# Kernel optimization log

Hardware: AMD Instinct MI355X
Metric: run time of the kernel (lower is better)

The kernel has to match this reference:

```python
"""One inference step of a gated-parallel hybrid decoder (MLA + RWKV-7 time mixing, squared-ReLU MLP).

Layer (x DEPTH): h = RMSNorm(x); one combined projection h @ w_in whose columns are split into
  [MLA q-latent | MLA kv-latent | MLA rotary key | RWKV r,k,v,w-lora,a-lora,g-lora | gate_mla | gate_rwkv];
  branch A = multi-head latent attention (compressed latent c_kv + shared decoupled rotary key),
  branch B = RWKV-7 time mixing (token shift, data-dependent decay, vector-valued delta-rule state);
  each branch is projected to D_MODEL, merged as sigmoid(gate_mla)*A + sigmoid(gate_rwkv)*B, then w_out;
  x += merged; x += relu(RMSNorm(x) @ w_up)^2 @ w_down.  Final RMSNorm.
16 learned meta tokens are prepended to every prompt (positions 0..15) and dropped from y_prompt.

Inputs:
  x_prompt (BATCH, SEQ, D_MODEL), x_sample (DEC_BATCH, DEC_SEQ, D_MODEL)
  cache_kv (DEPTH, N_POOL, PAGE_SIZE, KV_LORA+QK_ROPE): paged MLA rows [normed latent | roped key]
  page_table (DEC_BATCH, PAST_LEN//PAGE_SIZE) int32
  state_wkv (DEPTH, DEC_BATCH, RWKV_HEADS, HEAD_SIZE, HEAD_SIZE): RWKV matrix state [value, key]
  state_shift (DEC_BATCH leading, DEPTH first) (DEPTH, DEC_BATCH, RWKV_COLS): last projected RWKV row
Returns the tuple:
  (y_prompt (BATCH, SEQ, D_MODEL),
   y_sample (DEC_BATCH, DEC_SEQ, D_MODEL),
   kv_prompt (DEPTH, BATCH, N_META+SEQ, KV_WIDTH),
   wkv_prompt (DEPTH, BATCH, RWKV_HEADS, HEAD_SIZE, HEAD_SIZE),
   shift_prompt (DEPTH, BATCH, RWKV_COLS),
   kv_sample (DEPTH, DEC_BATCH, DEC_SEQ, KV_WIDTH),
   wkv_sample (DEPTH, DEC_BATCH, RWKV_HEADS, HEAD_SIZE, HEAD_SIZE),
   shift_sample (DEPTH, DEC_BATCH, RWKV_COLS))
"""
import math, functools
import jax, jax.numpy as jnp
from jax import lax

D_MODEL = 1024
BATCH = 8
SEQ = 2048
DEPTH = 1
DEC_BATCH = 128
DEC_SEQ = 1
PAST_LEN = 8192
PAGE_SIZE = 128

N_META = 16
MLA_HEADS = 8
QK_NOPE = 64
QK_ROPE = 32
V_DIM = 64
Q_LORA = 384
KV_LORA = 256
KV_WIDTH = KV_LORA + QK_ROPE
ROPE_BASE = 10000.0
Q_BLOCK = 128
SM_SCALE = (QK_NOPE + QK_ROPE) ** -0.5
RWKV_HEADS = 8
HEAD_SIZE = 64
RWKV_WIDTH = RWKV_HEADS * HEAD_SIZE
W_LORA = 64
A_LORA = 64
G_LORA = 128
RWKV_COLS = 3 * RWKV_WIDTH + W_LORA + A_LORA + G_LORA
RWKV_SPLITS = [RWKV_WIDTH, 2 * RWKV_WIDTH, 3 * RWKV_WIDTH, 3 * RWKV_WIDTH + W_LORA, 3 * RWKV_WIDTH + W_LORA + A_LORA]
GN_EPS = 64e-5
MLA_COLS = Q_LORA + KV_LORA + QK_ROPE
IN_COLS = MLA_COLS + RWKV_COLS + 2 * D_MODEL
IN_SPLITS = [Q_LORA, Q_LORA + KV_LORA, MLA_COLS, MLA_COLS + RWKV_COLS]
D_FF = 4 * D_MODEL
NORM_EPS = 1e-6
NEG_INF = -1e30


def rms_norm(x, g):
    xf = x.astype(jnp.float32)
    y = xf * lax.rsqrt(jnp.mean(xf * xf, axis=-1, keepdims=True) + NORM_EPS)
    return (y * g.astype(jnp.float32)).astype(x.dtype)


def rope_angles(pos):
    inv = ROPE_BASE ** (-jnp.arange(0, QK_ROPE, 2, dtype=jnp.float32) / QK_ROPE)
    ang = pos.astype(jnp.float32)[:, None] * inv[None, :]
    return jnp.cos(ang), jnp.sin(ang)


def apply_rope(x, cos, sin):
    xf = x.astype(jnp.float32)
    x1, x2 = xf[..., :QK_ROPE // 2], xf[..., QK_ROPE // 2:]
    return jnp.concatenate([x1 * cos - x2 * sin, x1 * sin + x2 * cos], axis=-1).astype(x.dtype)


def project_inputs(h, lw, pos):
    '''h (B,T,D) -> q_nope (B,T,H,NOPE), q_rope (B,T,H,ROPE), kv_rows (B,T,KV_WIDTH), rwkv cols, gate cols.'''
    B, T = h.shape[:2]
    z = h @ lw['w_in']
    q_in, kv_in, kr_in, rw_cols, gate_in = jnp.split(z, IN_SPLITS, axis=-1)
    cos, sin = rope_angles(pos)
    q = (rms_norm(q_in, lw['g_q']) @ lw['w_uq']).reshape(B, T, MLA_HEADS, QK_NOPE + QK_ROPE)
    q_nope = q[..., :QK_NOPE]
    q_rope = apply_rope(q[..., QK_NOPE:], cos[:, None, :], sin[:, None, :])
    kv_rows = jnp.concatenate([rms_norm(kv_in, lw['g_kv']), apply_rope(kr_in, cos, sin)], axis=-1)
    return q_nope, q_rope, kv_rows, rw_cols, gate_in


def mla_attend_prompt(q_nope, q_rope, kv_rows, lw):
    '''Causal MLA over the prompt in 128-query blocks with explicit per-head keys/values. -> (B,T,H,V) f32.'''
    f32 = jnp.float32
    B, T = kv_rows.shape[:2]
    c_kv = kv_rows[..., :KV_LORA].astype(f32)
    k_rope = kv_rows[..., KV_LORA:].astype(f32)
    k_nope = jnp.einsum('btc,chn->bthn', c_kv, lw['w_uk'].astype(f32).reshape(KV_LORA, MLA_HEADS, QK_NOPE))
    v = jnp.einsum('btc,chv->bthv', c_kv, lw['w_uv'].astype(f32).reshape(KV_LORA, MLA_HEADS, V_DIM))
    nb = -(-T // Q_BLOCK)
    tp = nb * Q_BLOCK

    def to_blocks(t):
        t = jnp.pad(t.astype(f32), [(0, 0), (0, tp - T)] + [(0, 0)] * (t.ndim - 2))
        return jnp.moveaxis(t.reshape((B, nb, Q_BLOCK) + t.shape[2:]), 1, 0)

    k_pos = jnp.arange(T)

    def one_block(args):
        qn, qr, i = args
        q_pos = i * Q_BLOCK + jnp.arange(Q_BLOCK)
        s = (jnp.einsum('bqhn,bkhn->bhqk', qn, k_nope) + jnp.einsum('bqhr,bkr->bhqk', qr, k_rope)) * SM_SCALE
        s = jnp.where(k_pos[None, :] <= q_pos[:, None], s, NEG_INF)
        return jnp.einsum('bhqk,bkhv->bqhv', jax.nn.softmax(s, axis=-1), v)

    o = lax.map(one_block, (to_blocks(q_nope), to_blocks(q_rope), jnp.arange(nb)))
    return jnp.moveaxis(o, 0, 1).reshape(B, tp, MLA_HEADS, V_DIM)[:, :T]


def softmax_merge(carry, s, vals):
    '''Online-softmax update. s (B,H,Q,K) f32, vals (B,K,C).'''
    m, l, acc = carry
    m_new = jnp.maximum(m, s.max(axis=-1))
    alpha = jnp.exp(m - m_new)
    p = jnp.exp(s - m_new[..., None])
    l = l * alpha + p.sum(axis=-1)
    acc = acc * alpha[..., None] + jnp.einsum('bhqk,bkc->bhqc', p, vals)
    return (m_new, l, acc)


def mla_attend_sample(q_nope, q_rope, kv_rows, lw, cache_kv, page_table):
    '''MLA for new tokens in absorbed latent form: past read page by page through page_table, then the
    new tokens causally among themselves. -> (Bd,S,H,V) f32.'''
    f32 = jnp.float32
    Bd, S = kv_rows.shape[:2]
    w_uk = lw['w_uk'].astype(f32).reshape(KV_LORA, MLA_HEADS, QK_NOPE)
    w_uv = lw['w_uv'].astype(f32).reshape(KV_LORA, MLA_HEADS, V_DIM)
    q_lat = jnp.einsum('bqhn,chn->bqhc', q_nope.astype(f32), w_uk)
    qf = jnp.concatenate([q_lat, q_rope.astype(f32)], axis=-1) * SM_SCALE

    def page_step(carry, pages):
        rows = cache_kv[pages].astype(f32)
        s = jnp.einsum('bqhc,bkc->bhqk', qf, rows)
        return softmax_merge(carry, s, rows[..., :KV_LORA]), None

    init = (jnp.full((Bd, MLA_HEADS, S), NEG_INF, f32),
            jnp.zeros((Bd, MLA_HEADS, S), f32),
            jnp.zeros((Bd, MLA_HEADS, S, KV_LORA), f32))
    carry, _ = lax.scan(page_step, init, page_table.T)
    kvn = kv_rows.astype(f32)
    s = jnp.einsum('bqhc,bkc->bhqk', qf, kvn)
    s = jnp.where(jnp.tril(jnp.ones((S, S), bool)), s, NEG_INF)
    m, l, acc = softmax_merge(carry, s, kvn[..., :KV_LORA])
    o_lat = acc / l[..., None]
    return jnp.einsum('bhqc,chv->bqhv', o_lat, w_uv)


def wkv_scan(S0, r, w, k, v, a, b):
    '''RWKV-7 per-token state update S = S diag(w) + (S a) b^T + v k^T ; y = S r.  inputs (B,T,H,N).'''
    def step(S, inp):
        r_t, w_t, k_t, v_t, a_t, b_t = inp
        sa = jnp.einsum('bhvk,bhk->bhv', S, a_t)
        S = S * w_t[:, :, None, :] + sa[..., None] * b_t[:, :, None, :] + v_t[..., None] * k_t[:, :, None, :]
        return S, jnp.einsum('bhvk,bhk->bhv', S, r_t)
    xs = (jnp.swapaxes(r, 0, 1), jnp.swapaxes(w, 0, 1), jnp.swapaxes(k, 0, 1),
          jnp.swapaxes(v, 0, 1), jnp.swapaxes(a, 0, 1), jnp.swapaxes(b, 0, 1))
    S, y = lax.scan(step, S0, xs)
    return S, jnp.swapaxes(y, 0, 1)


def rwkv_branch(cols, shift0, wkv0, lw):
    '''cols (B,T,RWKV_COLS) projected rows; shift0 (B,RWKV_COLS) previous projected row. -> (B,T,RWKV_WIDTH) f32, state.'''
    f32 = jnp.float32
    B, T = cols.shape[:2]
    c = cols.astype(f32)
    prev = jnp.concatenate([shift0[:, None].astype(f32), c[:, :-1]], axis=1)
    z = c + (prev - c) * lw['mu_shift'].astype(f32)
    r, k, v, w_in, a_in, g_in = jnp.split(z, RWKV_SPLITS, axis=-1)
    w_log = lw['w0'].astype(f32) + jnp.tanh(w_in) @ lw['w2'].astype(f32)
    decay = jnp.exp(-jnp.exp(-jax.nn.softplus(-w_log) - 0.5))
    a = jax.nn.sigmoid(lw['a0'].astype(f32) + a_in @ lw['a2'].astype(f32))
    g = jax.nn.sigmoid(g_in) @ lw['g2'].astype(f32)
    hs = (RWKV_HEADS, HEAD_SIZE)
    r, k, v, decay, a = [t.reshape(B, T, RWKV_HEADS, HEAD_SIZE) for t in (r, k, v, decay, a)]
    kk = k * lw['k_k'].astype(f32).reshape(hs)
    kk = kk / jnp.maximum(jnp.sqrt(jnp.sum(kk * kk, axis=-1, keepdims=True)), 1e-12)
    k = k * (1.0 + (a - 1.0) * lw['k_a'].astype(f32).reshape(hs))
    S, y = wkv_scan(wkv0.astype(f32), r, decay, k, v, -kk, kk * a)
    mu = jnp.mean(y, axis=-1, keepdims=True)
    var = jnp.mean(jnp.square(y - mu), axis=-1, keepdims=True)
    y = (y - mu) * lax.rsqrt(var + GN_EPS) * lw['ln_w'].astype(f32).reshape(hs) + lw['ln_b'].astype(f32).reshape(hs)
    y = y + jnp.sum(r * k * lw['r_k'].astype(f32), axis=-1, keepdims=True) * v
    return y.reshape(B, T, RWKV_WIDTH) * g, S


def hybrid_layer(x, pos, attend, wkv0, shift0, lw):
    B, T = x.shape[:2]
    h = rms_norm(x, lw['g_mix'])
    q_nope, q_rope, kv_rows, rw_cols, gate_in = project_inputs(h, lw, pos)
    o_mla = attend(q_nope, q_rope, kv_rows, lw).reshape(B, T, MLA_HEADS * V_DIM).astype(x.dtype) @ lw['w_o_mla']
    o_rwkv, wkv_new = rwkv_branch(rw_cols, shift0, wkv0, lw)
    o_rwkv = o_rwkv.astype(x.dtype) @ lw['w_o_rwkv']
    g_mla, g_rwkv = jnp.split(jax.nn.sigmoid(gate_in), 2, axis=-1)
    x = x + (g_mla * o_mla + g_rwkv * o_rwkv) @ lw['w_out']
    h2 = rms_norm(x, lw['g_ffn'])
    x = x + jnp.square(jax.nn.relu(h2 @ lw['w_up'])) @ lw['w_down']
    return x, kv_rows, wkv_new, rw_cols[:, -1]


def setup_inputs(seed: int = 0) -> dict:
    key = jax.random.key(seed)
    keys = iter(jax.random.split(key, 48))

    def nrm(shape, scale):
        return scale * jax.random.normal(next(keys), shape, jnp.float32)

    def gain(shape):
        return 1.0 + nrm(shape, 0.02)

    L = DEPTH
    n_pages = PAST_LEN // PAGE_SIZE
    n_used = DEC_BATCH * n_pages
    n_pool = (n_used * 5) // 4
    x_prompt = nrm((BATCH, SEQ, D_MODEL), 1.0)
    x_sample = nrm((DEC_BATCH, DEC_SEQ, D_MODEL), 1.0)
    cache_kv = nrm((L, n_pool, PAGE_SIZE, KV_WIDTH), 1.0)
    page_table = jax.random.permutation(next(keys), n_pool)[:n_used].reshape(DEC_BATCH, n_pages).astype(jnp.int32)
    state_wkv = nrm((L, DEC_BATCH, RWKV_HEADS, HEAD_SIZE, HEAD_SIZE), 0.5)
    state_shift = nrm((L, DEC_BATCH, RWKV_COLS), 1.0)
    return {
        'x_prompt': x_prompt,
        'x_sample': x_sample,
        'cache_kv': cache_kv,
        'page_table': page_table,
        'state_wkv': state_wkv,
        'state_shift': state_shift,
        'meta_tokens': nrm((N_META, D_MODEL), 1.0),
        'g_final': gain((D_MODEL,)),
        'g_mix': gain((L, D_MODEL)),
        'w_in': nrm((L, D_MODEL, IN_COLS), D_MODEL ** -0.5),
        'g_q': gain((L, Q_LORA)),
        'w_uq': nrm((L, Q_LORA, MLA_HEADS * (QK_NOPE + QK_ROPE)), Q_LORA ** -0.5),
        'g_kv': gain((L, KV_LORA)),
        'w_uk': nrm((L, KV_LORA, MLA_HEADS * QK_NOPE), KV_LORA ** -0.5),
        'w_uv': nrm((L, KV_LORA, MLA_HEADS * V_DIM), KV_LORA ** -0.5),
        'w_o_mla': nrm((L, MLA_HEADS * V_DIM, D_MODEL), (MLA_HEADS * V_DIM) ** -0.5),
        'mu_shift': jax.random.uniform(next(keys), (L, RWKV_COLS), jnp.float32),
        'w0': -3.0 + nrm((L, RWKV_WIDTH), 1.0),
        'w2': nrm((L, W_LORA, RWKV_WIDTH), 0.5 * W_LORA ** -0.5),
        'a0': nrm((L, RWKV_WIDTH), 0.3),
        'a2': nrm((L, A_LORA, RWKV_WIDTH), 0.5 * A_LORA ** -0.5),
        'g2': nrm((L, G_LORA, RWKV_WIDTH), G_LORA ** -0.5),
        'k_k': 0.85 + nrm((L, RWKV_WIDTH), 0.02),
        'k_a': 1.0 + nrm((L, RWKV_WIDTH), 0.02),
        'r_k': nrm((L, RWKV_HEADS, HEAD_SIZE), 0.1),
        'ln_w': gain((L, RWKV_WIDTH)),
        'ln_b': nrm((L, RWKV_WIDTH), 0.02),
        'w_o_rwkv': nrm((L, RWKV_WIDTH, D_MODEL), RWKV_WIDTH ** -0.5),
        'w_out': nrm((L, D_MODEL, D_MODEL), D_MODEL ** -0.5),
        'g_ffn': gain((L, D_MODEL)),
        'w_up': nrm((L, D_MODEL, D_FF), D_MODEL ** -0.5),
        'w_down': nrm((L, D_FF, D_MODEL), D_FF ** -0.5),
    }


def reference(x_prompt, x_sample, cache_kv, page_table, state_wkv, state_shift, meta_tokens, g_final,
              g_mix, w_in, g_q, w_uq, g_kv, w_uk, w_uv, w_o_mla, mu_shift, w0, w2, a0, a2, g2,
              k_k, k_a, r_k, ln_w, ln_b, w_o_rwkv, w_out, g_ffn, w_up, w_down):
    b_p = x_prompt.shape[0]
    s_s = x_sample.shape[1]
    meta = jnp.broadcast_to(meta_tokens[None].astype(x_prompt.dtype), (b_p, N_META, D_MODEL))
    xp = jnp.concatenate([meta, x_prompt], axis=1)
    xs = x_sample
    pos_p = jnp.arange(xp.shape[1])
    pos_s = PAST_LEN + jnp.arange(s_s)
    wkv_zero = jnp.zeros((b_p, RWKV_HEADS, HEAD_SIZE, HEAD_SIZE), jnp.float32)
    shift_zero = jnp.zeros((b_p, RWKV_COLS), jnp.float32)
    kv_p, wkv_p, sh_p, kv_s, wkv_s, sh_s = [], [], [], [], [], []
    for layer in range(DEPTH):
        lw = dict(g_mix=g_mix[layer], w_in=w_in[layer], g_q=g_q[layer], w_uq=w_uq[layer], g_kv=g_kv[layer],
                  w_uk=w_uk[layer], w_uv=w_uv[layer], w_o_mla=w_o_mla[layer], mu_shift=mu_shift[layer],
                  w0=w0[layer], w2=w2[layer], a0=a0[layer], a2=a2[layer], g2=g2[layer], k_k=k_k[layer],
                  k_a=k_a[layer], r_k=r_k[layer], ln_w=ln_w[layer], ln_b=ln_b[layer],
                  w_o_rwkv=w_o_rwkv[layer], w_out=w_out[layer], g_ffn=g_ffn[layer], w_up=w_up[layer],
                  w_down=w_down[layer])
        xp, kv, wkv, sh = hybrid_layer(xp, pos_p, mla_attend_prompt, wkv_zero, shift_zero, lw)
        kv_p.append(kv)
        wkv_p.append(wkv)
        sh_p.append(sh)
        attend_s = functools.partial(mla_attend_sample, cache_kv=cache_kv[layer], page_table=page_table)
        xs, kv, wkv, sh = hybrid_layer(xs, pos_s, attend_s, state_wkv[layer], state_shift[layer], lw)
        kv_s.append(kv)
        wkv_s.append(wkv)
        sh_s.append(sh)
    y_prompt = rms_norm(xp, g_final)[:, N_META:]
    y_sample = rms_norm(xs, g_final)
    return (y_prompt, y_sample,
            jnp.stack(kv_p).astype(cache_kv.dtype),
            jnp.stack(wkv_p).astype(state_wkv.dtype),
            jnp.stack(sh_p).astype(state_shift.dtype),
            jnp.stack(kv_s).astype(cache_kv.dtype),
            jnp.stack(wkv_s).astype(state_wkv.dtype),
            jnp.stack(sh_s).astype(state_shift.dtype))
```

## Files before the change

kernel.hip:

```cpp
#include <hip/hip_runtime.h>
#include <cstdio>
#include <cstdint>
#define LAS __attribute__((address_space(3)))
#define MK_LAUNCHES 1
namespace pg8 {
#define PG8_LAS __attribute__((address_space(3)))
typedef unsigned short bf16_t;
typedef short bf16x8 __attribute__((ext_vector_type(8)));
typedef float f32x4 __attribute__((ext_vector_type(4)));
typedef unsigned u32x4 __attribute__((ext_vector_type(4)));
constexpr int BM = 256, BK = 64, HALF = 128, HTB = HALF * BK * 2  , STAGE_BYTES = 8 * HTB, NXCD = 8, WGM = 8;

__host__ __device__ __forceinline__ int lds_byte(int r, int c) { const int st = (r >> 4) * 2 + (c >> 5), rr = r & 15, cc = c & 31, ob = rr * 64 + cc * 2; return st * 1024 + (ob ^ (((ob >> 9) & 1) << 5)); }
__host__ __device__ __forceinline__ void stage_rc(int b, int& R, int& C) { const int st = b / 1024, sb = b % 1024, swz = sb ^ (((sb >> 9) & 1) << 5); R = (st >> 1) * 16 + swz / 64; C = (st & 1) * 32 + (swz % 64) / 2; }
__host__ __device__ __forceinline__ int perm32(int rho) { const int n = rho >> 4, i = rho & 15; return 8 * (i >> 2) + 4 * n + (i & 3); }

struct Unit { int pm, pn; };
struct Gemm { const bf16_t* A; const bf16_t* Bt; int M, N, K; };

struct StaticOrder {
    int nM, nN, nwg, G, c;
    __host__ __device__ void init(int M, int N, int G_, int c_) { nM = M / BM; nN = N / BM; nwg = nM * nN; G = G_; c = c_; }
    __host__ __device__ bool next(int i, Unit& u) const {
        const long L = (long)i * G + c; if (L >= nwg) return false;
        int wgid = (int)L; { const int q = nwg / NXCD, r = nwg % NXCD, xcd = wgid % NXCD, off = wgid / NXCD; wgid = (xcd < r ? xcd * (q + 1) : r * (q + 1) + (xcd - r) * q) + off; }
        const int nig = WGM * nN, gid = wgid / nig, fm = gid * WGM, gsz = (nM - fm) < WGM ? (nM - fm) : WGM;
        u.pm = fm + ((wgid % nig) % gsz); u.pn = (wgid % nig) / gsz; return true;
    }
    __device__ __forceinline__ void a_ready(const Unit&) const {}
    __device__ __forceinline__ void done(const Unit&) const {}
};


template <class Epi, class Sched, bool ALIGN_EPI = false, bool SP2 = false>
__device__ __forceinline__ void gemm_phase(PG8_LAS unsigned char* lds, const Gemm g, const Sched& S, const Epi& E) {
    const int tid = threadIdx.x, wid = __builtin_amdgcn_readfirstlane(tid >> 6), lane = tid & 63, wr = wid >> 2, wc = wid & 3, fr = lane & 15, fq = lane >> 4;
    const int K = g.K, nt = K / BK;
    unsigned voffA[2], voffB[2];
#pragma unroll
    for (int i = 0; i < 2; ++i) { int R, C; stage_rc(tid * 16 + i * 8192, R, C); const int Rb = Epi::PERM ? ((R & ~31) + perm32(R & 31)) : R;
        voffA[i] = (unsigned)(R * K + C) * 2u; voffB[i] = (unsigned)(Rb * K + C) * 2u; }
    const size_t kstep = (size_t)(BK * 2);
    const size_t hstep = (size_t)HALF * K * 2;
    const size_t tstep = 2 * hstep;
    const unsigned ldsw = (unsigned)wid * 1024u;
    const int aoff = lds_byte(wr * 64 + fr, fq * 8), boff = lds_byte(wc * 32 + fr, fq * 8);
#define PG8_SA(b, h) (((b) * 2 + (h)) * HTB)
#define PG8_SB(b, h) ((4 + (b) * 2 + (h)) * HTB)
#define PG8_STAGE(bufoff, gbase, voff) do { _Pragma("unroll") for (int _i = 0; _i < 2; ++_i) \
        __builtin_amdgcn_global_load_lds((const unsigned*)((const char*)(gbase) + (voff)[_i]), (PG8_LAS unsigned*)(lds + (bufoff) + ldsw + _i * 8192), 16, 0, 0); } while (0)
#define PG8_LDA(dst, b, h) do { _Pragma("unroll") for (int m = 0; m < 4; ++m) _Pragma("unroll") for (int k = 0; k < 2; ++k) dst[m][k] = *(const PG8_LAS bf16x8*)(lds + PG8_SA(b, h) + aoff + m * 2048 + k * 1024); } while (0)
#define PG8_LDB(dst, b, h) do { _Pragma("unroll") for (int n = 0; n < 2; ++n) _Pragma("unroll") for (int k = 0; k < 2; ++k) dst[n][k] = *(const PG8_LAS bf16x8*)(lds + PG8_SB(b, h) + boff + n * 2048 + k * 1024); } while (0)
#define PG8_MMA(ai, bj, At, Bt) do { __builtin_amdgcn_s_setprio(1); _Pragma("unroll") for (int m = 0; m < 4; ++m) _Pragma("unroll") for (int n = 0; n < 2; ++n) _Pragma("unroll") for (int k = 0; k < 2; ++k) \
        acc[ai][bj][m][n] = __builtin_amdgcn_mfma_f32_16x16x32_bf16(Bt[n][k], At[m][k], acc[ai][bj][m][n], 0, 0, 0); __builtin_amdgcn_s_setprio(0); } while (0)
#define PG8_WAIT_V(n) asm volatile("s_waitcnt vmcnt(" #n ")" ::: "memory")
#define PG8_WAIT_L(n) asm volatile("s_waitcnt lgkmcnt(" #n ")" ::: "memory")
#define PG8_BAR __builtin_amdgcn_s_barrier()
#define PG8_SCHED __builtin_amdgcn_sched_barrier(0)
    Unit cur, nxt; int ui = 0;
    if (!S.next(0, cur)) return;
    f32x4 acc[2][2][4][2];
#pragma unroll
    for (int a = 0; a < 2; ++a)
#pragma unroll
        for (int b = 0; b < 2; ++b)
#pragma unroll
            for (int m = 0; m < 4; ++m)
#pragma unroll
                for (int n = 0; n < 2; ++n) acc[a][b][m][n] = (f32x4){0.f, 0.f, 0.f, 0.f};
    bf16x8 At[4][2], B0[2][2], B1[2][2];
    const char* cA = (const char*)g.A + (size_t)cur.pm * tstep; const char* cB = (const char*)g.Bt + (size_t)cur.pn * tstep;
    S.a_ready(cur);
    if constexpr (SP2) {
        PG8_STAGE(PG8_SB(0, 0), cB, voffB); PG8_STAGE(PG8_SB(0, 1), cB + hstep, voffB); PG8_STAGE(PG8_SA(0, 0), cA, voffA); PG8_STAGE(PG8_SA(0, 1), cA + hstep, voffA);
        if (wr == 1) PG8_BAR;
        PG8_WAIT_V(2); PG8_BAR;
        PG8_STAGE(PG8_SB(1, 0), cB + kstep, voffB); PG8_STAGE(PG8_SA(1, 0), cA + kstep, voffA); PG8_STAGE(PG8_SB(1, 1), cB + hstep + kstep, voffB);
        PG8_WAIT_V(6); PG8_BAR;
    } else {
        PG8_STAGE(PG8_SB(0, 0), cB, voffB); PG8_STAGE(PG8_SA(0, 0), cA, voffA); PG8_STAGE(PG8_SB(0, 1), cB + hstep, voffB); PG8_STAGE(PG8_SA(0, 1), cA + hstep, voffA);
        if (wr == 1) PG8_BAR;
        PG8_WAIT_V(4); PG8_BAR;
        PG8_STAGE(PG8_SB(1, 0), cB + kstep, voffB); PG8_STAGE(PG8_SA(1, 0), cA + kstep, voffA); PG8_STAGE(PG8_SB(1, 1), cB + hstep + kstep, voffB);
        PG8_WAIT_V(6); PG8_BAR;
    }
    for (;;) {
        const bool has_next = S.next(ui + 1, nxt);
        const char* nA = has_next ? (const char*)g.A + (size_t)nxt.pm * tstep : cA; const char* nB = has_next ? (const char*)g.Bt + (size_t)nxt.pn * tstep : cB;
_Pragma("nounroll")
        for (int t = 0; t < nt; t += 2) {
            const bool last = (t == nt - 2);
            const char* a1 = cA + (size_t)(t + 1) * kstep;
            const char* a2 = last ? nA : cA + (size_t)(t + 2) * kstep; const char* b2 = last ? nB : cB + (size_t)(t + 2) * kstep;
            const char* a3 = a2 + kstep; const char* b3 = b2 + kstep;
            if (last && has_next) S.a_ready(nxt);
            if constexpr (SP2) {
            PG8_LDB(B0, 0, 0); PG8_LDB(B1, 0, 1); PG8_SCHED; PG8_LDA(At, 0, 0); PG8_STAGE(PG8_SA(1, 1), a1 + hstep, voffA);
            PG8_WAIT_V(8); PG8_WAIT_L(0); PG8_BAR; PG8_MMA(0, 0, At, B0); PG8_MMA(0, 1, At, B1); PG8_BAR; PG8_SCHED;
            PG8_LDA(At, 0, 1); PG8_STAGE(PG8_SB(0, 0), b2, voffB); PG8_STAGE(PG8_SB(0, 1), b2 + hstep, voffB); PG8_STAGE(PG8_SA(0, 0), a2, voffA);
            PG8_WAIT_V(8); PG8_WAIT_L(0); PG8_BAR; PG8_MMA(1, 0, At, B0); PG8_MMA(1, 1, At, B1); PG8_BAR; PG8_SCHED;
            PG8_LDB(B0, 1, 0); PG8_LDB(B1, 1, 1); PG8_SCHED; PG8_LDA(At, 1, 0); PG8_STAGE(PG8_SA(0, 1), a2 + hstep, voffA);
            PG8_WAIT_V(8); PG8_WAIT_L(0); PG8_BAR; PG8_MMA(0, 0, At, B0); PG8_MMA(0, 1, At, B1); PG8_BAR; PG8_SCHED;
            PG8_LDA(At, 1, 1); PG8_STAGE(PG8_SB(1, 0), b3, voffB); PG8_STAGE(PG8_SB(1, 1), b3 + hstep, voffB); PG8_STAGE(PG8_SA(1, 0), a3, voffA);
            PG8_WAIT_V(8); PG8_WAIT_L(0); PG8_BAR; PG8_MMA(1, 0, At, B0); PG8_MMA(1, 1, At, B1); PG8_BAR; PG8_SCHED;
            } else {
            PG8_LDB(B0, 0, 0); PG8_SCHED; PG8_LDA(At, 0, 0); PG8_STAGE(PG8_SA(1, 1), a1 + hstep, voffA);
            PG8_WAIT_L(8); PG8_BAR; PG8_WAIT_L(0); PG8_MMA(0, 0, At, B0); PG8_BAR; PG8_SCHED;
            PG8_LDB(B1, 0, 1); PG8_STAGE(PG8_SB(0, 0), b2, voffB);
            PG8_BAR; PG8_WAIT_L(0); PG8_MMA(0, 1, At, B1); PG8_BAR;
            PG8_LDA(At, 0, 1); PG8_STAGE(PG8_SA(0, 0), a2, voffA);
            PG8_BAR; PG8_WAIT_L(0); PG8_MMA(1, 0, At, B0); PG8_BAR; PG8_SCHED;
            PG8_STAGE(PG8_SB(0, 1), b2 + hstep, voffB);
            PG8_WAIT_V(6); PG8_BAR; PG8_MMA(1, 1, At, B1); PG8_BAR;
            PG8_LDB(B0, 1, 0); PG8_SCHED; PG8_LDA(At, 1, 0); PG8_STAGE(PG8_SA(0, 1), a2 + hstep, voffA);
            PG8_WAIT_L(8); PG8_BAR; PG8_WAIT_L(0); PG8_MMA(0, 0, At, B0); PG8_BAR; PG8_SCHED;
            PG8_LDB(B1, 1, 1); PG8_STAGE(PG8_SB(1, 0), b3, voffB);
            PG8_BAR; PG8_WAIT_L(0); PG8_MMA(0, 1, At, B1); PG8_BAR;
            PG8_LDA(At, 1, 1); PG8_STAGE(PG8_SA(1, 0), a3, voffA);
            PG8_BAR; PG8_WAIT_L(0); PG8_MMA(1, 0, At, B0); PG8_BAR; PG8_SCHED;
            PG8_STAGE(PG8_SB(1, 1), b3 + hstep, voffB);
            PG8_WAIT_V(6); PG8_BAR; PG8_MMA(1, 1, At, B1); PG8_BAR;
            }
        }
        if constexpr (ALIGN_EPI) { if (wr == 0) PG8_BAR; }
        if constexpr (!Epi::AFTER_DRAIN) { E(acc, cur, wr, wc, fr, fq); S.done(cur); }
        if (!has_next) break;
#pragma unroll
        for (int a = 0; a < 2; ++a)
#pragma unroll
            for (int b = 0; b < 2; ++b)
#pragma unroll
                for (int m = 0; m < 4; ++m)
#pragma unroll
                    for (int n = 0; n < 2; ++n) acc[a][b][m][n] = (f32x4){0.f, 0.f, 0.f, 0.f};
        cur = nxt; cA = nA; cB = nB; ++ui;
        if constexpr (ALIGN_EPI) { if (wr == 1) PG8_BAR; }
    }
    PG8_WAIT_V(0);
    if constexpr (!ALIGN_EPI) { if (wr == 0) PG8_BAR; }
    PG8_BAR;
    if constexpr (Epi::AFTER_DRAIN) { E.fused(acc, cur, wr, wc, fr, fq, lds, wid, lane); S.done(cur); }
#undef PG8_SA
#undef PG8_SB
#undef PG8_STAGE
#undef PG8_LDA
#undef PG8_LDB
#undef PG8_MMA
#undef PG8_WAIT_V
#undef PG8_WAIT_L
#undef PG8_BAR
#undef PG8_SCHED
}
}
#define GAS __attribute__((address_space(1)))
#define XB_TMO      128
#define XB_XCNT(j)  (256  + 64 * (j))
#define XB_XSUB(j)  (1280 + 64 * (j))
#define XB_XGEN(j)  (2304 + 64 * (j))
#define XB_TOP      3328
#define XB_TOPGEN   3392
#define XCD_BAR_WORDS 3456
#define XB_SPIN_CAP (1u << 18)

__device__ __forceinline__ unsigned xb_ld(unsigned* p)              { return __hip_atomic_load(p, __ATOMIC_RELAXED, __HIP_MEMORY_SCOPE_AGENT); }
__device__ __forceinline__ unsigned xb_add(unsigned* p, unsigned v) { return __hip_atomic_fetch_add(p, v, __ATOMIC_RELAXED, __HIP_MEMORY_SCOPE_AGENT); }
__device__ __forceinline__ unsigned xb_xcc_id() { return (unsigned)__builtin_amdgcn_s_getreg((3 << 11) | 20) & 0xFu; }
#define XB_SPIN(cond, bar) do { unsigned _sp = 0; while (cond) { __builtin_amdgcn_s_sleep(1); \
    if ((++_sp & 255u) == 0u) { if (xb_ld(&(bar)[XB_TMO])) break; if (_sp > XB_SPIN_CAP) { atomicAdd(&(bar)[XB_TMO], 1u); break; } } } } while (0)

struct XcdBarrier {
    unsigned* bar; unsigned x;
    volatile LAS unsigned* st;
};

__device__ __forceinline__ XcdBarrier xcd_barrier_post(unsigned* bar, volatile LAS unsigned* st) {
    XcdBarrier b; b.bar = bar; b.x = xb_xcc_id(); b.st = st;
    if (threadIdx.x == 0) (void)xb_add(&bar[XB_XCNT(b.x)], 1u);
    return b;
}
__device__ __forceinline__ void xcd_barrier_complete(unsigned* bar, unsigned x, unsigned& nloc, unsigned& nx) {
    const unsigned G = gridDim.x * gridDim.y * gridDim.z;
    unsigned sum, cnt, mine, sp = 0u;
    for (;;) {
        sum = 0u; cnt = 0u; mine = 0u;
#pragma unroll
        for (unsigned j = 0; j < 16; ++j) { const unsigned c = xb_ld(&bar[XB_XCNT(j)]); sum += c; cnt += (c > 0u) ? 1u : 0u; mine = (j == x) ? c : mine; }
        if (sum == G) break;
        __builtin_amdgcn_s_sleep(1);
        if ((++sp & 255u) == 0u) { if (xb_ld(&bar[XB_TMO])) break; if (sp > XB_SPIN_CAP) { atomicAdd(&bar[XB_TMO], 1u); break; } }
    }
    nloc = mine > 0u ? mine : 1u; nx = cnt > 0u ? cnt : 1u;
}

__device__ __forceinline__ void xcd_barrier(const XcdBarrier& b) {
    asm volatile("s_waitcnt vmcnt(0)" ::: "memory");
    __syncthreads();
    if (threadIdx.x == 0) {
        unsigned* bar = b.bar;
        __builtin_amdgcn_s_waitcnt(0);
        unsigned nloc = b.st[0], nx = b.st[1];
        if (nloc == 0u) { xcd_barrier_complete(bar, b.x, nloc, nx); b.st[0] = nloc; b.st[1] = nx; }
        const unsigned old = xb_add(&bar[XB_XSUB(b.x)], 1u);
        const unsigned gen = old / nloc;
        if (old + 1u == (gen + 1u) * nloc) {
            __builtin_amdgcn_fence(__ATOMIC_RELEASE, "agent");
            asm volatile("s_waitcnt vmcnt(0)" ::: "memory");
            const unsigned og = xb_add(&bar[XB_TOP], 1u);
            const unsigned tg = og / nx;
            if (og + 1u == (tg + 1u) * nx) xb_add(&bar[XB_TOPGEN], 1u);
            else XB_SPIN(xb_ld(&bar[XB_TOPGEN]) == tg, bar);
            __builtin_amdgcn_fence(__ATOMIC_ACQUIRE, "agent");
            xb_add(&bar[XB_XGEN(b.x)], 1u);
            asm volatile("s_waitcnt vmcnt(0)" ::: "memory");
        } else {
            XB_SPIN(xb_ld(&bar[XB_XGEN(b.x)]) == gen, bar);
            __builtin_amdgcn_fence(__ATOMIC_ACQUIRE, "agent");
            asm volatile("s_waitcnt vmcnt(0)" ::: "memory");
        }
    }
    __syncthreads();
}

using pg8::bf16_t; using pg8::bf16x8; using pg8::f32x4; using pg8::Unit;
typedef float f32x16 __attribute__((ext_vector_type(16)));
typedef float f32x2_t __attribute__((ext_vector_type(2)));
typedef __bf16 bf16x2_t __attribute__((ext_vector_type(2)));
typedef unsigned u32x2 __attribute__((ext_vector_type(2)));
typedef unsigned u32x4 __attribute__((ext_vector_type(4)));

constexpr int DM = 1024, NBATCH = 8, SEQ = 2048, NMETA = 16, TPOS = 2064, DECB = 128, PASTLEN = 8192, PAGESZ = 128, NPAGES = 64;
constexpr int NHEAD = 8, QLORA = 384, KVLORA = 256, KVW = 288;
constexpr int RWW = 512, RWCOLS = 1792, INCOLS = 4512, INPAD = 4608, DFF = 4096;
constexpr int MMAIN = 16384, ROW_META = 16384, ROW_SAMP = 16400, ROW_PAD = 16528, MROWS = 16640;
constexpr int KPITCH = 2112;
constexpr int ROPE_SAMP = 2064;
constexpr float NORM_EPS = 1e-6f, GN_EPS = 64e-5f;
constexpr float QSCALE = 0.10206207261596577f * 1.4426950408889634f;
constexpr int NTHREADS = 512, NWAVES = 8;
constexpr int LDS_RING = 131072, LDS_MISC = LDS_RING, LDS_BYTES = LDS_RING + 1024;

constexpr size_t al256(size_t x) { return (x + 255) & ~(size_t)255; }
constexpr size_t WS_CTL   = 0;
constexpr size_t WS_SSQ1  = 65536;
constexpr size_t WS_SSQ2  = WS_SSQ1 + al256((size_t)MROWS * 4);
constexpr size_t WS_ZERO_END = WS_SSQ2 + al256((size_t)MROWS * 4);
constexpr size_t WS_WIN   = al256(WS_ZERO_END);
constexpr size_t WS_WUQ   = WS_WIN   + (size_t)INPAD * DM * 2;
constexpr size_t WS_WQABS = WS_WUQ   + (size_t)768 * 384 * 2;
constexpr size_t WS_WKV   = WS_WQABS + (size_t)2048 * 384 * 2;
constexpr size_t WS_WLORA = WS_WKV   + (size_t)1024 * 256 * 2;
constexpr size_t WS_WOM   = WS_WLORA + (size_t)1536 * 256 * 2;
constexpr size_t WS_WOR   = WS_WOM   + (size_t)1024 * 512 * 2;
constexpr size_t WS_WOUT  = WS_WOR   + (size_t)1024 * 512 * 2;
constexpr size_t WS_WUP   = WS_WOUT  + (size_t)1024 * 1024 * 2;
constexpr size_t WS_WDN   = WS_WUP   + (size_t)4096 * 1024 * 2;
constexpr size_t WS_ROPE  = WS_WDN   + (size_t)1024 * 4096 * 2;
constexpr size_t WS_XB    = al256(WS_ROPE + (size_t)2065 * 32 * 4);
constexpr size_t WS_ZS    = WS_XB    + (size_t)MROWS * 1024 * 2;
constexpr size_t WS_RW    = WS_ZS    + (size_t)MROWS * 768 * 4;
constexpr size_t WS_GATE  = WS_RW    + (size_t)MROWS * 1792 * 4;
constexpr size_t WS_QN    = WS_GATE  + (size_t)MROWS * 2048 * 2;
constexpr size_t WS_CKV   = WS_QN    + (size_t)MROWS * 384 * 2;
constexpr size_t WS_LIN   = WS_CKV   + (size_t)MROWS * 256 * 2;
constexpr size_t WS_ZR    = WS_LIN   + (size_t)MROWS * 256 * 2;
constexpr size_t WS_ZK    = WS_ZR    + (size_t)MROWS * 512 * 4;
constexpr size_t WS_ZV    = WS_ZK    + (size_t)MROWS * 512 * 4;
constexpr size_t WS_KKN   = WS_ZV    + (size_t)MROWS * 512 * 4;
constexpr size_t WS_DEC   = WS_KKN   + (size_t)MROWS * 512 * 4;
constexpr size_t WS_K2    = WS_DEC   + (size_t)MROWS * 512 * 4;
constexpr size_t WS_B2    = WS_K2    + (size_t)MROWS * 512 * 4;
constexpr size_t WS_Y     = WS_B2    + (size_t)MROWS * 512 * 4;
constexpr size_t WS_GB    = WS_Y     + (size_t)MROWS * 512 * 4;
constexpr size_t WS_KN    = WS_GB    + (size_t)MROWS * 512 * 2;
constexpr size_t WS_KR    = WS_KN    + (size_t)NBATCH * KPITCH * 512 * 2;
constexpr size_t WS_VT    = WS_KR    + (size_t)NBATCH * KPITCH * 32 * 2;
constexpr size_t WS_Q     = WS_VT    + (size_t)NBATCH * 512 * KPITCH * 2;
constexpr size_t WS_QF    = WS_Q     + (size_t)MROWS * 768 * 2;
constexpr size_t WS_PART  = al256(WS_QF + (size_t)DECB * 8 * 288 * 2);
constexpr size_t WS_O     = al256(WS_PART + (size_t)1024 * 8 * 260 * 4);
constexpr size_t WS_ORW   = WS_O     + (size_t)MROWS * 512 * 2;
constexpr size_t WS_MRG   = WS_ORW   + (size_t)MROWS * 512 * 2;
constexpr size_t WS_X1    = WS_MRG   + (size_t)MROWS * 1024 * 2;
constexpr size_t WS_X1B   = WS_X1    + (size_t)MROWS * 1024 * 4;
constexpr size_t WS_ACT   = WS_X1B   + (size_t)MROWS * 1024 * 2;
constexpr size_t WS_X2    = WS_ACT   + (size_t)MROWS * 4096 * 2;
constexpr size_t WS_END   = WS_X2    + (size_t)MROWS * 1024 * 4;

constexpr size_t OUT_YP  = 0;
constexpr size_t OUT_YS  = OUT_YP  + (size_t)NBATCH * SEQ * DM;
constexpr size_t OUT_KVP = OUT_YS  + (size_t)DECB * DM;
constexpr size_t OUT_WKVP= OUT_KVP + (size_t)NBATCH * TPOS * KVW;
constexpr size_t OUT_SHP = OUT_WKVP+ (size_t)NBATCH * 8 * 64 * 64;
constexpr size_t OUT_KVS = OUT_SHP + (size_t)NBATCH * RWCOLS;
constexpr size_t OUT_WKVS= OUT_KVS + (size_t)DECB * KVW;
constexpr size_t OUT_SHS = OUT_WKVS+ (size_t)DECB * 8 * 64 * 64;
constexpr size_t OUT_END = OUT_SHS + (size_t)DECB * RWCOLS;

enum { I_XP = 0, I_XS, I_CACHE, I_PT, I_SWKV, I_SSHIFT, I_META, I_GFINAL, I_GMIX, I_WIN, I_GQ, I_WUQ, I_GKV, I_WUK, I_WUV, I_WOM, I_MU, I_W0, I_W2, I_A0, I_A2, I_G2,
       I_KK, I_KA, I_RK, I_LNW, I_LNB, I_WOR, I_WOUT, I_GFFN, I_WUP, I_WDN, N_IN };

struct Args { const void* in[N_IN]; float* out; unsigned char* ws; int ph_lo, ph_hi; };
#define INF(i) ((const float*)A.in[i])
#define WSP(T, off) ((T*)(A.ws + (off)))

__device__ __forceinline__ unsigned pk_bf16(float lo, float hi) { f32x2_t v = {lo, hi}; bf16x2_t b = __builtin_convertvector(v, bf16x2_t); return __builtin_bit_cast(unsigned, b); }
__device__ __forceinline__ bf16_t f2bf(float f) { return (bf16_t)(pk_bf16(f, 0.f) & 0xffffu); }
__device__ __forceinline__ float bf2f(bf16_t b) { return __uint_as_float((unsigned)b << 16); }
__device__ __forceinline__ u32x2 pk4(f32x4 v) { u32x2 r; r.x = pk_bf16(v[0], v[1]); r.y = pk_bf16(v[2], v[3]); return r; }
__device__ __forceinline__ float sigmoidf_(float x) { return __builtin_amdgcn_rcpf(1.0f + __expf(-x)); }
__device__ __forceinline__ float wave_sum(float v) {
#pragma unroll
    for (int o = 1; o < 64; o <<= 1) v += __shfl_xor(v, o);
    return v;
}
__device__ __forceinline__ float dpp_f(float x, const int ctrl_sel) {
    int xi = __builtin_bit_cast(int, x), r;
    if (ctrl_sel == 0) r = __builtin_amdgcn_update_dpp(0, xi, 0xB1, 0xF, 0xF, true);
    else if (ctrl_sel == 1) r = __builtin_amdgcn_update_dpp(0, xi, 0x4E, 0xF, 0xF, true);
    else if (ctrl_sel == 2) r = __builtin_amdgcn_update_dpp(0, xi, 0x141, 0xF, 0xF, true);
    else r = __builtin_amdgcn_update_dpp(0, xi, 0x140, 0xF, 0xF, true);
    return __builtin_bit_cast(float, r);
}
__device__ __forceinline__ float row16_sum(float x) { x += dpp_f(x, 0); x += dpp_f(x, 1); x += dpp_f(x, 2); x += dpp_f(x, 3); return x; }

struct XSrc { const float* xp; const float* meta; const float* xs; };
__device__ __forceinline__ const float* xrow_ptr(const XSrc& X, int row) {
    if (row < MMAIN) return X.xp + (size_t)row * DM;
    if (row < ROW_SAMP) return X.meta + (size_t)(row - ROW_META) * DM;
    if (row < ROW_PAD) return X.xs + (size_t)(row - ROW_SAMP) * DM;
    return nullptr;
}
__device__ __forceinline__ int rope_idx(int row) {
    if (row < MMAIN) return NMETA + (row & (SEQ - 1));
    if (row < ROW_SAMP) return row - ROW_META;
    if (row < ROW_PAD) return ROPE_SAMP;
    return 0;
}

__device__ __forceinline__ int win_cmap(int n) {
    if (n < 256) return 384 + n;
    if (n < 640) return n - 256;
    if (n < 672) return n;
    if (n < 768) return -1;
    return n - 96;
}
struct TJob { const float* src; int ldsrc; const float* kscale; bf16_t* dst; int ldd; int N, K; int mode; };
__device__ __forceinline__ void transpose_tile(const TJob& J, int tile, LAS float* scr) {
    const int ntk = J.K >> 6, tn = tile / ntk, tk = tile - tn * ntk, tid = threadIdx.x;
    {
        const int n_l = tid & 63, k0 = tid >> 6, n = tn * 64 + n_l, c = J.mode ? win_cmap(n) : n;
#pragma unroll
        for (int i = 0; i < 8; ++i) {
            const int k_l = k0 + 8 * i, k = tk * 64 + k_l;
            float v = 0.f;
            if (c >= 0) { v = J.src[(size_t)k * J.ldsrc + c]; if (J.kscale) v *= J.kscale[k]; }
            scr[k_l * 65 + n_l] = v;
        }
    }
    __syncthreads();
    {
        const int k_l = tid & 63, n0 = tid >> 6;
#pragma unroll
        for (int i = 0; i < 8; ++i) {
            const int n_l = n0 + 8 * i;
            J.dst[(size_t)(tn * 64 + n_l) * J.ldd + tk * 64 + k_l] = f2bf(scr[k_l * 65 + n_l]);
        }
    }
    __syncthreads();
}
constexpr int NJOBS = 12;
__device__ __forceinline__ TJob get_job(const Args& A, int j) {
    TJob J; J.kscale = nullptr; J.mode = 0;
    switch (j) {
    case 0:  J.src = INF(I_WIN);  J.ldsrc = INCOLS; J.kscale = INF(I_GMIX); J.dst = WSP(bf16_t, WS_WIN); J.ldd = 1024; J.N = INPAD; J.K = 1024; J.mode = 1; break;
    case 1:  J.src = INF(I_WUQ);  J.ldsrc = 768;  J.kscale = INF(I_GQ); J.dst = WSP(bf16_t, WS_WUQ); J.ldd = 384; J.N = 768; J.K = 384; break;
    case 2:  J.src = INF(I_WUK);  J.ldsrc = 512;  J.dst = WSP(bf16_t, WS_WKV); J.ldd = 256; J.N = 512; J.K = 256; break;
    case 3:  J.src = INF(I_WUV);  J.ldsrc = 512;  J.dst = WSP(bf16_t, WS_WKV) + (size_t)512 * 256; J.ldd = 256; J.N = 512; J.K = 256; break;
    case 4:  J.src = INF(I_W2);   J.ldsrc = 512;  J.dst = WSP(bf16_t, WS_WLORA); J.ldd = 256; J.N = 512; J.K = 64; break;
    case 5:  J.src = INF(I_A2);   J.ldsrc = 512;  J.dst = WSP(bf16_t, WS_WLORA) + (size_t)512 * 256 + 64; J.ldd = 256; J.N = 512; J.K = 64; break;
    case 6:  J.src = INF(I_G2);   J.ldsrc = 512;  J.dst = WSP(bf16_t, WS_WLORA) + (size_t)1024 * 256 + 128; J.ldd = 256; J.N = 512; J.K = 128; break;
    case 7:  J.src = INF(I_WOM);  J.ldsrc = 1024; J.dst = WSP(bf16_t, WS_WOM); J.ldd = 512; J.N = 1024; J.K = 512; break;
    case 8:  J.src = INF(I_WOR);  J.ldsrc = 1024; J.dst = WSP(bf16_t, WS_WOR); J.ldd = 512; J.N = 1024; J.K = 512; break;
    case 9:  J.src = INF(I_WOUT); J.ldsrc = 1024; J.dst = WSP(bf16_t, WS_WOUT); J.ldd = 1024; J.N = 1024; J.K = 1024; break;
    case 10: J.src = INF(I_WUP);  J.ldsrc = 4096; J.kscale = INF(I_GFFN); J.dst = WSP(bf16_t, WS_WUP); J.ldd = 1024; J.N = 4096; J.K = 1024; break;
    default: J.src = INF(I_WDN);  J.ldsrc = 1024; J.dst = WSP(bf16_t, WS_WDN); J.ldd = 4096; J.N = 1024; J.K = 4096; break;
    }
    return J;
}
__device__ __forceinline__ void p0_prologue(const Args& A, LAS unsigned char* lds) {
    const int tid = threadIdx.x, lane = tid & 63, wid = tid >> 6, G = gridDim.x;
    {
        int base = 0;
        for (int j = 0; j < NJOBS; ++j) {
            const TJob J = get_job(A, j);
            const int nt = (J.N >> 6) * (J.K >> 6);
            int t = ((int)blockIdx.x - base % G + G) % G;
            for (; t < nt; t += G) transpose_tile(J, t, (LAS float*)lds);
            base += nt;
        }
    }
    const int gtid = blockIdx.x * NTHREADS + tid, gthreads = G * NTHREADS;
    for (int i = gtid; i < 1536 * 256; i += gthreads) {
        const int n = i >> 8, k = i & 255, blk = n >> 9;
        const bool nz = (blk == 0) ? (k < 64) : (blk == 1) ? (k >= 64 && k < 128) : (k >= 128);
        if (!nz) WSP(bf16_t, WS_WLORA)[i] = 0;
    }
    for (int i = gtid; i < 2048 * 384; i += gthreads) {
        const int k = i % 384, n = i / 384, h = n >> 8, c = n & 255;
        const float* a = INF(I_WUQ) + (size_t)k * 768 + h * 96;
        const float* b = INF(I_WUK) + (size_t)c * 512 + h * 64;
        float s = 0.f;
#pragma unroll
        for (int q = 0; q < 16; ++q) { const f32x4 av = *(const f32x4*)(a + 4 * q), bv = *(const f32x4*)(b + 4 * q); s += av[0] * bv[0] + av[1] * bv[1] + av[2] * bv[2] + av[3] * bv[3]; }
        WSP(bf16_t, WS_WQABS)[i] = f2bf(s * INF(I_GQ)[k]);
    }
    for (int i = gtid; i < 2065 * 16; i += gthreads) {
        const int idx = i >> 4, f = i & 15;
        const double pos = (idx == ROPE_SAMP) ? (double)PASTLEN : (double)idx;
        const double ang = pos * pow(10000.0, -(double)f / 16.0);
        WSP(float, WS_ROPE)[idx * 32 + f] = (float)cos(ang);
        WSP(float, WS_ROPE)[idx * 32 + 16 + f] = (float)sin(ang);
    }
    for (int row = blockIdx.x * NWAVES + wid; row < MROWS; row += G * NWAVES) {
        const XSrc XS{INF(I_XP), INF(I_META), INF(I_XS)};
        const float* xr = xrow_ptr(XS, row);
        bf16_t* o = WSP(bf16_t, WS_XB) + (size_t)row * DM;
        f32x4 v[4]; float ss = 0.f;
#pragma unroll
        for (int i = 0; i < 4; ++i) { v[i] = xr ? *(const f32x4*)(xr + i * 256 + lane * 4) : (f32x4){0.f, 0.f, 0.f, 0.f}; ss += v[i][0] * v[i][0] + v[i][1] * v[i][1] + v[i][2] * v[i][2] + v[i][3] * v[i][3]; }
        ss = wave_sum(ss);
        const float rs = rsqrtf(ss * (1.0f / DM) + NORM_EPS);
#pragma unroll
        for (int i = 0; i < 4; ++i) *(u32x2*)(o + i * 256 + lane * 4) = pk4(v[i] * rs);
    }
}

#define EPI_ROWS_BEGIN _Pragma("unroll") for (int ai = 0; ai < 2; ++ai) _Pragma("unroll") for (int m = 0; m < 4; ++m) { const int row = u.pm * 256 + ai * 128 + wr * 64 + m * 16 + fr;
#define EPI_COLS_BEGIN _Pragma("unroll") for (int bj = 0; bj < 2; ++bj) _Pragma("unroll") for (int n = 0; n < 2; ++n) { const int col = u.pn * 256 + bj * 128 + wc * 32 + n * 16 + fq * 4; const f32x4 v = acc[ai][bj][m][n];
#define EPI_END }

struct EpiG1 {
    static constexpr bool PERM = false, AFTER_DRAIN = false;
    float* zs; float* rw; bf16_t* gate;
    __device__ __forceinline__ void operator()(const f32x4 (&acc)[2][2][4][2], const Unit& u, int wr, int wc, int fr, int fq) const {
        EPI_ROWS_BEGIN
            EPI_COLS_BEGIN
                if (u.pn < 3) *(f32x4*)(zs + (size_t)row * 768 + col) = v;
                else if (u.pn < 10) *(f32x4*)(rw + (size_t)row * RWCOLS + (col - 768)) = v;
                else { f32x4 s; s[0] = sigmoidf_(v[0]); s[1] = sigmoidf_(v[1]); s[2] = sigmoidf_(v[2]); s[3] = sigmoidf_(v[3]); *(u32x2*)(gate + (size_t)row * 2048 + (col - 2560)) = pk4(s); }
            EPI_END
        EPI_END
    }
};
struct EpiKV {
    static constexpr bool PERM = false, AFTER_DRAIN = false;
    bf16_t* kn; bf16_t* vt;
    __device__ __forceinline__ void operator()(const f32x4 (&acc)[2][2][4][2], const Unit& u, int wr, int wc, int fr, int fq) const {
        EPI_ROWS_BEGIN
            int b0, b1, pos;
            if (row < MMAIN) { b0 = row >> 11; b1 = b0 + 1; pos = NMETA + (row & (SEQ - 1)); }
            else if (row < ROW_SAMP) { b0 = 0; b1 = NBATCH; pos = row - ROW_META; }
            else { b0 = 0; b1 = 0; pos = 0; }
            EPI_COLS_BEGIN
                if (u.pn < 2) { const u32x2 w = pk4(v); for (int b = b0; b < b1; ++b) *(u32x2*)(kn + ((size_t)b * KPITCH + pos) * 512 + col) = w; }
                else { const int hv = col - 512;
                    for (int b = b0; b < b1; ++b) { bf16_t* p = vt + ((size_t)b * 512 + hv) * KPITCH + pos;
                        p[0] = f2bf(v[0]); p[KPITCH] = f2bf(v[1]); p[2 * KPITCH] = f2bf(v[2]); p[3 * KPITCH] = f2bf(v[3]); } }
            EPI_END
        EPI_END
    }
};
struct EpiLora {
    static constexpr bool PERM = false, AFTER_DRAIN = false;
    const float* w0; const float* a0; const float* k_a; const float* zk; const float* kkn; float* dec; float* k2; float* b2; bf16_t* gb;
    __device__ __forceinline__ void operator()(const f32x4 (&acc)[2][2][4][2], const Unit& u, int wr, int wc, int fr, int fq) const {
        EPI_ROWS_BEGIN
            EPI_COLS_BEGIN
                if (u.pn < 2) {
                    const f32x4 w = *(const f32x4*)(w0 + col); f32x4 d;
#pragma unroll
                    for (int e = 0; e < 4; ++e) d[e] = __expf(-0.6065306597126334f * sigmoidf_(w[e] + v[e]));
                    *(f32x4*)(dec + (size_t)row * 512 + col) = d;
                } else if (u.pn < 4) {
                    const int c = col - 512;
                    const f32x4 a0v = *(const f32x4*)(a0 + c), kav = *(const f32x4*)(k_a + c), zkv = *(const f32x4*)(zk + (size_t)row * 512 + c), nk = *(const f32x4*)(kkn + (size_t)row * 512 + c);
                    f32x4 ko, bo;
#pragma unroll
                    for (int e = 0; e < 4; ++e) { const float a = sigmoidf_(a0v[e] + v[e]); ko[e] = zkv[e] * (1.0f + (a - 1.0f) * kav[e]); bo[e] = -nk[e] * a; }
                    *(f32x4*)(k2 + (size_t)row * 512 + c) = ko; *(f32x4*)(b2 + (size_t)row * 512 + c) = bo;
                } else {
                    *(u32x2*)(gb + (size_t)row * 512 + (col - 1024)) = pk4(v);
                }
            EPI_END
        EPI_END
    }
};
struct EpiQ {
    static constexpr bool PERM = false, AFTER_DRAIN = false;
    bf16_t* q; bf16_t* qf; const float* rope;
    __device__ __forceinline__ void operator()(const f32x4 (&acc)[2][2][4][2], const Unit& u, int wr, int wc, int fr, int fq) const {
        EPI_ROWS_BEGIN
            const int ri = rope_idx(row);
#pragma unroll
            for (int bj = 0; bj < 2; ++bj) {
                const int cb = u.pn * 256 + bj * 128 + wc * 32;
                const int g32 = cb >> 5, h = g32 / 3, part = g32 - 3 * h;
                f32x4 v0 = acc[ai][bj][m][0] * QSCALE, v1 = acc[ai][bj][m][1] * QSCALE;
                if (part == 2) {
                    const f32x4 cs = *(const f32x4*)(rope + ri * 32 + fq * 4), sn = *(const f32x4*)(rope + ri * 32 + 16 + fq * 4);
                    const f32x4 o0 = v0 * cs - v1 * sn, o1 = v0 * sn + v1 * cs; v0 = o0; v1 = o1;
                    if (row >= ROW_SAMP && row < ROW_PAD) { bf16_t* p = qf + ((size_t)(row - ROW_SAMP) * 8 + h) * 288 + 256 + fq * 4; *(u32x2*)p = pk4(v0); *(u32x2*)(p + 16) = pk4(v1); }
                }
                bf16_t* p = q + (size_t)row * 768 + cb + fq * 4;
                *(u32x2*)p = pk4(v0); *(u32x2*)(p + 16) = pk4(v1);
            }
        EPI_END
    }
};
struct EpiQabs {
    static constexpr bool PERM = false, AFTER_DRAIN = false;
    bf16_t* qf;
    __device__ __forceinline__ void operator()(const f32x4 (&acc)[2][2][4][2], const Unit& u, int wr, int wc, int fr, int fq) const {
        EPI_ROWS_BEGIN
            const int sb = row - (ROW_SAMP - ROW_META);
            EPI_COLS_BEGIN
                if (sb >= 0 && sb < DECB) { const int h = col >> 8, c = col & 255; *(u32x2*)(qf + ((size_t)sb * 8 + h) * 288 + c) = pk4(v * QSCALE); }
            EPI_END
        EPI_END
    }
};
struct EpiG4 {
    static constexpr bool PERM = false, AFTER_DRAIN = false;
    const bf16_t* gate; bf16_t* mrg;
    __device__ __forceinline__ void operator()(const f32x4 (&acc)[2][2][4][2], const Unit& u, int wr, int wc, int fr, int fq) const {
        EPI_ROWS_BEGIN
            EPI_COLS_BEGIN
                const u32x2 g = *(const u32x2*)(gate + (size_t)row * 2048 + col);
                f32x4 o; o[0] = v[0] * __uint_as_float(g.x << 16); o[1] = v[1] * __uint_as_float(g.x & 0xffff0000u); o[2] = v[2] * __uint_as_float(g.y << 16); o[3] = v[3] * __uint_as_float(g.y & 0xffff0000u);
                *(u32x2*)(mrg + (size_t)row * 1024 + col) = pk4(o);
            EPI_END
        EPI_END
    }
};
struct EpiG5 {
    static constexpr bool PERM = false, AFTER_DRAIN = false;
    const bf16_t* gate; bf16_t* mrg;
    __device__ __forceinline__ void operator()(const f32x4 (&acc)[2][2][4][2], const Unit& u, int wr, int wc, int fr, int fq) const {
        EPI_ROWS_BEGIN
            EPI_COLS_BEGIN
                const u32x2 g = *(const u32x2*)(gate + (size_t)row * 2048 + 1024 + col);
                const u32x2 t = *(const u32x2*)(mrg + (size_t)row * 1024 + col);
                f32x4 o; o[0] = __uint_as_float(t.x << 16) + v[0] * __uint_as_float(g.x << 16); o[1] = __uint_as_float(t.x & 0xffff0000u) + v[1] * __uint_as_float(g.x & 0xffff0000u);
                o[2] = __uint_as_float(t.y << 16) + v[2] * __uint_as_float(g.y << 16); o[3] = __uint_as_float(t.y & 0xffff0000u) + v[3] * __uint_as_float(g.y & 0xffff0000u);
                *(u32x2*)(mrg + (size_t)row * 1024 + col) = pk4(o);
            EPI_END
        EPI_END
    }
};
struct EpiG6 {
    static constexpr bool PERM = false, AFTER_DRAIN = false;
    XSrc X; float* x1; bf16_t* x1b; float* ssq;
    __device__ __forceinline__ void operator()(const f32x4 (&acc)[2][2][4][2], const Unit& u, int wr, int wc, int fr, int fq) const {
        EPI_ROWS_BEGIN
            const float* xr = xrow_ptr(X, row); float ss = 0.f;
            EPI_COLS_BEGIN
                const f32x4 xv = xr ? *(const f32x4*)(xr + col) : (f32x4){0.f, 0.f, 0.f, 0.f};
                const f32x4 o = xv + v;
                ss += o[0] * o[0] + o[1] * o[1] + o[2] * o[2] + o[3] * o[3];
                *(f32x4*)(x1 + (size_t)row * 1024 + col) = o; *(u32x2*)(x1b + (size_t)row * 1024 + col) = pk4(o);
            EPI_END
            ss += __shfl_xor(ss, 16); ss += __shfl_xor(ss, 32);
            if (fq == 0) atomicAdd(ssq + row, ss);
        EPI_END
    }
};
struct EpiG7 {
    static constexpr bool PERM = false, AFTER_DRAIN = false;
    const float* ssq; bf16_t* act;
    __device__ __forceinline__ void operator()(const f32x4 (&acc)[2][2][4][2], const Unit& u, int wr, int wc, int fr, int fq) const {
        EPI_ROWS_BEGIN
            const float rs = rsqrtf(ssq[row] * (1.0f / DM) + NORM_EPS);
            EPI_COLS_BEGIN
                f32x4 o;
#pragma unroll
                for (int e = 0; e < 4; ++e) { const float t = fmaxf(v[e] * rs, 0.f); o[e] = t * t; }
                *(u32x2*)(act + (size_t)row * DFF + col) = pk4(o);
            EPI_END
        EPI_END
    }
};
struct EpiG8 {
    static constexpr bool PERM = false, AFTER_DRAIN = false;
    const float* x1; float* x2; float* ssq;
    __device__ __forceinline__ void operator()(const f32x4 (&acc)[2][2][4][2], const Unit& u, int wr, int wc, int fr, int fq) const {
        EPI_ROWS_BEGIN
            float ss = 0.f;
            EPI_COLS_BEGIN
                const f32x4 o = *(const f32x4*)(x1 + (size_t)row * 1024 + col) + v;
                ss += o[0] * o[0] + o[1] * o[1] + o[2] * o[2] + o[3] * o[3];
                *(f32x4*)(x2 + (size_t)row * 1024 + col) = o;
            EPI_END
            ss += __shfl_xor(ss, 16); ss += __shfl_xor(ss, 32);
            if (fq == 0) atomicAdd(ssq + row, ss);
        EPI_END
    }
};

__device__ __forceinline__ void p2a_rows(const Args& A) {
    const int tid = threadIdx.x, lane = tid & 63, wid = tid >> 6, G = gridDim.x;
    const float* zs = WSP(float, WS_ZS); const float* rw = WSP(float, WS_RW); const float* rope = WSP(float, WS_ROPE);
    for (int row = blockIdx.x * NWAVES + wid; row < MROWS; row += G * NWAVES) {
        bf16_t* qn = WSP(bf16_t, WS_QN) + (size_t)row * 384; bf16_t* ckv = WSP(bf16_t, WS_CKV) + (size_t)row * 256; bf16_t* lin = WSP(bf16_t, WS_LIN) + (size_t)row * 256;
        if (row >= ROW_PAD) {
            *(u32x2*)(qn + lane * 4) = (u32x2){0u, 0u}; *(unsigned*)(qn + 256 + lane * 2) = 0u; *(u32x2*)(ckv + lane * 4) = (u32x2){0u, 0u}; *(u32x2*)(lin + lane * 4) = (u32x2){0u, 0u};
            continue;
        }
        int kind, b = 0, pos, ri; const float* prev;
        if (row < MMAIN) { kind = 0; b = row >> 11; const int t = row & (SEQ - 1); pos = NMETA + t; ri = pos; prev = rw + (size_t)(t == 0 ? ROW_META + NMETA - 1 : row - 1) * RWCOLS; }
        else if (row < ROW_SAMP) { kind = 1; pos = row - ROW_META; ri = pos; prev = (pos == 0) ? nullptr : rw + (size_t)(row - 1) * RWCOLS; }
        else { kind = 2; b = row - ROW_SAMP; pos = 0; ri = ROPE_SAMP; prev = INF(I_SSHIFT) + (size_t)b * RWCOLS; }
        const float* z = zs + (size_t)row * 768;
        {
            const f32x4 kv = *(const f32x4*)(z + lane * 4);
            const float ss = wave_sum(kv[0] * kv[0] + kv[1] * kv[1] + kv[2] * kv[2] + kv[3] * kv[3]);
            const float rs = rsqrtf(ss * (1.0f / KVLORA) + NORM_EPS);
            const f32x4 c = kv * rs * *(const f32x4*)(INF(I_GKV) + lane * 4);
            *(u32x2*)(ckv + lane * 4) = pk4(c);
            if (kind == 0) *(f32x4*)(A.out + OUT_KVP + ((size_t)b * TPOS + pos) * KVW + lane * 4) = c;
            else if (kind == 1) { for (int bb = 0; bb < NBATCH; ++bb) *(f32x4*)(A.out + OUT_KVP + ((size_t)bb * TPOS + pos) * KVW + lane * 4) = c; }
            else *(f32x4*)(A.out + OUT_KVS + (size_t)b * KVW + lane * 4) = c;
        }
        {
            const f32x4 q0 = *(const f32x4*)(z + 256 + lane * 4); const f32x2_t q1 = *(const f32x2_t*)(z + 512 + lane * 2);
            const float ss = wave_sum(q0[0] * q0[0] + q0[1] * q0[1] + q0[2] * q0[2] + q0[3] * q0[3] + q1[0] * q1[0] + q1[1] * q1[1]);
            const float rs = rsqrtf(ss * (1.0f / QLORA) + NORM_EPS);
            *(u32x2*)(qn + lane * 4) = pk4(q0 * rs); *(unsigned*)(qn + 256 + lane * 2) = pk_bf16(q1[0] * rs, q1[1] * rs);
        }
        if (lane < 16) {
            const float x1 = z[640 + lane], x2 = z[656 + lane], cs = rope[ri * 32 + lane], sn = rope[ri * 32 + 16 + lane];
            const float o1 = x1 * cs - x2 * sn, o2 = x1 * sn + x2 * cs;
            if (kind == 2) { float* o = A.out + OUT_KVS + (size_t)b * KVW + 256; o[lane] = o1; o[16 + lane] = o2; }
            else {
                const int b0 = (kind == 0) ? b : 0, b1 = (kind == 0) ? b + 1 : NBATCH;
                for (int bb = b0; bb < b1; ++bb) {
                    float* o = A.out + OUT_KVP + ((size_t)bb * TPOS + pos) * KVW + 256; o[lane] = o1; o[16 + lane] = o2;
                    bf16_t* kr = WSP(bf16_t, WS_KR) + ((size_t)bb * KPITCH + pos) * 32; kr[lane] = f2bf(o1); kr[16 + lane] = f2bf(o2);
                }
            }
        }
        {
            const float* c = rw + (size_t)row * RWCOLS; const float* mu = INF(I_MU);
            float* shout = (kind == 0 && (row & (SEQ - 1)) == SEQ - 1) ? A.out + OUT_SHP + (size_t)b * RWCOLS : (kind == 2) ? A.out + OUT_SHS + (size_t)b * RWCOLS : nullptr;
#pragma unroll
            for (int j = 0; j < 7; ++j) {
                const int col = 4 * (lane + 64 * j);
                const f32x4 cc = *(const f32x4*)(c + col), pp = prev ? *(const f32x4*)(prev + col) : (f32x4){0.f, 0.f, 0.f, 0.f}, mm = *(const f32x4*)(mu + col);
                const f32x4 zz = cc + (pp - cc) * mm;
                if (shout) *(f32x4*)(shout + col) = cc;
                if (j < 2) *(f32x4*)(WSP(float, WS_ZR) + (size_t)row * 512 + col) = zz;
                else if (j < 4) {
                    const int c2 = col - 512;
                    *(f32x4*)(WSP(float, WS_ZK) + (size_t)row * 512 + c2) = zz;
                    const f32x4 kk = zz * *(const f32x4*)(INF(I_KK) + c2);
                    const float ss = row16_sum(kk[0] * kk[0] + kk[1] * kk[1] + kk[2] * kk[2] + kk[3] * kk[3]);
                    const float inv = -1.0f / fmaxf(sqrtf(ss), 1e-12f);
                    *(f32x4*)(WSP(float, WS_KKN) + (size_t)row * 512 + c2) = kk * inv;
                } else if (j < 6) *(f32x4*)(WSP(float, WS_ZV) + (size_t)row * 512 + (col - 1024)) = zz;
                else {
                    f32x4 o;
                    if (lane < 16) { for (int e = 0; e < 4; ++e) o[e] = tanhf(zz[e]); }
                    else if (lane < 32) o = zz;
                    else { for (int e = 0; e < 4; ++e) o[e] = sigmoidf_(zz[e]); }
                    *(u32x2*)(lin + lane * 4) = pk4(o);
                }
            }
        }
    }
}

__device__ __forceinline__ void attn_unit(const Args& A, int b, int h, int qblk, int wid, int lane) {
    const int c = lane & 31, hh = lane >> 5;
    const int qrow = b * SEQ + qblk * 256 + wid * 32 + c, qpos = NMETA + qblk * 256 + wid * 32 + c;
    const bf16_t* qp = WSP(bf16_t, WS_Q) + (size_t)qrow * 768 + h * 96 + 8 * hh;
    bf16x8 qf[6];
#pragma unroll
    for (int s = 0; s < 6; ++s) qf[s] = *(const bf16x8*)(qp + 16 * s);
    f32x16 o0, o1;
#pragma unroll
    for (int i = 0; i < 16; ++i) { o0[i] = 0.f; o1[i] = 0.f; }
    float mrun = -1e30f, lrun = 0.f;
    const int nkt = 8 * qblk + wid + 2;
    const bf16_t* kn = WSP(bf16_t, WS_KN) + (size_t)b * KPITCH * 512 + h * 64 + 8 * hh;
    const bf16_t* kr = WSP(bf16_t, WS_KR) + (size_t)b * KPITCH * 32 + 8 * hh;
    const bf16_t* vt = WSP(bf16_t, WS_VT) + ((size_t)(b * 8 + h) * 64 + c) * KPITCH + 4 * hh;
    const int qmin = NMETA + qblk * 256 + wid * 32;
    for (int kt = 0; kt < nkt; ++kt) {
        const int kpos = 32 * kt + c;
        bf16x8 kf[6];
#pragma unroll
        for (int s = 0; s < 4; ++s) kf[s] = *(const bf16x8*)(kn + (size_t)kpos * 512 + 16 * s);
#pragma unroll
        for (int s = 0; s < 2; ++s) kf[4 + s] = *(const bf16x8*)(kr + (size_t)kpos * 32 + 16 * s);
        u32x2 vlo[2][2], vhi[2][2];
#pragma unroll
        for (int mt = 0; mt < 2; ++mt)
#pragma unroll
            for (int s = 0; s < 2; ++s) { const bf16_t* p = vt + (size_t)(32 * mt) * KPITCH + 32 * kt + 16 * s; vlo[mt][s] = *(const u32x2*)p; vhi[mt][s] = *(const u32x2*)(p + 8); }
        f32x16 sa;
#pragma unroll
        for (int i = 0; i < 16; ++i) sa[i] = 0.f;
#pragma unroll
        for (int s = 0; s < 6; ++s) sa = __builtin_amdgcn_mfma_f32_32x32x16_bf16(kf[s], qf[s], sa, 0, 0, 0);
        if (32 * kt + 31 > qmin) {
#pragma unroll
            for (int i = 0; i < 16; ++i) { const int key = 32 * kt + (i & 3) + 8 * (i >> 2) + 4 * hh; if (key > qpos) sa[i] = -1e30f; }
        }
        float mx = sa[0];
#pragma unroll
        for (int i = 1; i < 16; ++i) mx = fmaxf(mx, sa[i]);
        mx = fmaxf(mx, __shfl_xor(mx, 32));
        const float mnew = fmaxf(mrun, mx), alpha = exp2f(mrun - mnew);
        float ps = 0.f;
#pragma unroll
        for (int i = 0; i < 16; ++i) { sa[i] = exp2f(sa[i] - mnew); ps += sa[i]; }
        ps += __shfl_xor(ps, 32);
        lrun = lrun * alpha + ps; mrun = mnew;
        o0 *= alpha; o1 *= alpha;
#pragma unroll
        for (int s = 0; s < 2; ++s) {
            u32x4 pw; pw[0] = pk_bf16(sa[8 * s], sa[8 * s + 1]); pw[1] = pk_bf16(sa[8 * s + 2], sa[8 * s + 3]); pw[2] = pk_bf16(sa[8 * s + 4], sa[8 * s + 5]); pw[3] = pk_bf16(sa[8 * s + 6], sa[8 * s + 7]);
            const bf16x8 pf = __builtin_bit_cast(bf16x8, pw);
            u32x4 v0w; v0w[0] = vlo[0][s].x; v0w[1] = vlo[0][s].y; v0w[2] = vhi[0][s].x; v0w[3] = vhi[0][s].y;
            u32x4 v1w; v1w[0] = vlo[1][s].x; v1w[1] = vlo[1][s].y; v1w[2] = vhi[1][s].x; v1w[3] = vhi[1][s].y;
            o0 = __builtin_amdgcn_mfma_f32_32x32x16_bf16(__builtin_bit_cast(bf16x8, v0w), pf, o0, 0, 0, 0);
            o1 = __builtin_amdgcn_mfma_f32_32x32x16_bf16(__builtin_bit_cast(bf16x8, v1w), pf, o1, 0, 0, 0);
        }
    }
    const float inv = 1.0f / lrun;
    bf16_t* op = WSP(bf16_t, WS_O) + (size_t)qrow * 512 + h * 64 + 4 * hh;
#pragma unroll
    for (int g = 0; g < 4; ++g) {
        *(u32x2*)(op + 8 * g) = pk4((f32x4){o0[4 * g] * inv, o0[4 * g + 1] * inv, o0[4 * g + 2] * inv, o0[4 * g + 3] * inv});
        *(u32x2*)(op + 32 + 8 * g) = pk4((f32x4){o1[4 * g] * inv, o1[4 * g + 1] * inv, o1[4 * g + 2] * inv, o1[4 * g + 3] * inv});
    }
}
__device__ __forceinline__ void p3_attention(const Args& A) {
    const int tid = threadIdx.x, lane = tid & 63, wid = tid >> 6;
    for (int p = blockIdx.x; p < 256; p += gridDim.x) {
        const int b = p >> 5, h = (p >> 2) & 7, qq = p & 3;
        attn_unit(A, b, h, 7 - qq, wid, lane);
        attn_unit(A, b, h, qq, wid, lane);
    }
}

__device__ __forceinline__ void scan_sample_step(const Args& A, int slot, int lane) {
    const int sb = slot >> 3, h = slot & 7, rho = lane >> 4, kq = lane & 15, row = ROW_SAMP + sb;
    const size_t vo = (size_t)row * 512 + h * 64;
    const f32x4 rr = *(const f32x4*)(WSP(float, WS_ZR) + vo + 4 * kq), ww = *(const f32x4*)(WSP(float, WS_DEC) + vo + 4 * kq), kk = *(const f32x4*)(WSP(float, WS_K2) + vo + 4 * kq),
                aa = *(const f32x4*)(WSP(float, WS_KKN) + vo + 4 * kq), bb = *(const f32x4*)(WSP(float, WS_B2) + vo + 4 * kq);
    const float* s0 = INF(I_SWKV) + (size_t)slot * 4096; float* s1 = A.out + OUT_WKVS + (size_t)slot * 4096;
#pragma unroll 4
    for (int i = 0; i < 16; ++i) {
        const int v = 4 * i + rho;
        f32x4 S = *(const f32x4*)(s0 + v * 64 + 4 * kq);
        const float vv = WSP(float, WS_ZV)[vo + v];
        const float sa = row16_sum(S[0] * aa[0] + S[1] * aa[1] + S[2] * aa[2] + S[3] * aa[3]);
        S = S * ww + sa * bb + vv * kk;
        const float y = row16_sum(S[0] * rr[0] + S[1] * rr[1] + S[2] * rr[2] + S[3] * rr[3]);
        *(f32x4*)(s1 + v * 64 + 4 * kq) = S;
        if (kq == 0) WSP(float, WS_Y)[vo + v] = y;
    }
}
__device__ __forceinline__ void scan_prompt(const Args& A, int slot, int lane) {
    const int bh = slot >> 4, rg = slot & 15, b = bh >> 3, h = bh & 7, rho = lane >> 4, kq = lane & 15, v = 4 * rg + rho;
    const float* pr = WSP(float, WS_ZR) + h * 64 + 4 * kq; const float* pw = WSP(float, WS_DEC) + h * 64 + 4 * kq; const float* pk = WSP(float, WS_K2) + h * 64 + 4 * kq;
    const float* pa = WSP(float, WS_KKN) + h * 64 + 4 * kq; const float* pb = WSP(float, WS_B2) + h * 64 + 4 * kq; const float* pv = WSP(float, WS_ZV) + h * 64 + v;
    float* py = WSP(float, WS_Y) + h * 64 + v;
    f32x4 S = {0.f, 0.f, 0.f, 0.f};
    f32x4 R[4], W[4], K[4], Aa[4], Bb[4]; float V[4];
    auto rowof = [&](int t) -> size_t { return (size_t)(t < NMETA ? ROW_META + t : b * SEQ + (t - NMETA)) * 512; };
#pragma unroll
    for (int i = 0; i < 4; ++i) { const size_t ro = rowof(i); R[i] = *(const f32x4*)(pr + ro); W[i] = *(const f32x4*)(pw + ro); K[i] = *(const f32x4*)(pk + ro); Aa[i] = *(const f32x4*)(pa + ro); Bb[i] = *(const f32x4*)(pb + ro); V[i] = pv[ro]; }
    for (int t0 = 0; t0 < TPOS; t0 += 4) {
        f32x4 Rn[4], Wn[4], Kn[4], An[4], Bn[4]; float Vn[4];
        const int tn = (t0 + 4 < TPOS) ? t0 + 4 : t0;
#pragma unroll
        for (int i = 0; i < 4; ++i) { const size_t ro = rowof(tn + i); Rn[i] = *(const f32x4*)(pr + ro); Wn[i] = *(const f32x4*)(pw + ro); Kn[i] = *(const f32x4*)(pk + ro); An[i] = *(const f32x4*)(pa + ro); Bn[i] = *(const f32x4*)(pb + ro); Vn[i] = pv[ro]; }
#pragma unroll
        for (int i = 0; i < 4; ++i) {
            const float sa = row16_sum(S[0] * Aa[i][0] + S[1] * Aa[i][1] + S[2] * Aa[i][2] + S[3] * Aa[i][3]);
            S = S * W[i] + sa * Bb[i] + V[i] * K[i];
            const float y = row16_sum(S[0] * R[i][0] + S[1] * R[i][1] + S[2] * R[i][2] + S[3] * R[i][3]);
            if (kq == 0) py[rowof(t0 + i)] = y;
        }
#pragma unroll
        for (int i = 0; i < 4; ++i) { R[i] = Rn[i]; W[i] = Wn[i]; K[i] = Kn[i]; Aa[i] = An[i]; Bb[i] = Bn[i]; V[i] = Vn[i]; }
    }
    *(f32x4*)(A.out + OUT_WKVP + ((size_t)bh * 64 + v) * 64 + 4 * kq) = S;
}

__device__ __forceinline__ void decode_item(const Args& A, int item, int lane) {
    const int sb = item >> 3, chunk = item & 7, c = lane & 15, q = lane >> 4;
    bf16x8 qb[9];
    {
        const bf16_t* qp = WSP(bf16_t, WS_QF) + ((size_t)sb * 8 + (c & 7)) * 288 + 8 * q;
#pragma unroll
        for (int s = 0; s < 9; ++s) { bf16x8 t = *(const bf16x8*)(qp + 32 * s); if (c >= 8) { for (int e = 0; e < 8; ++e) t[e] = 0; } qb[s] = t; }
    }
    f32x4 acc[4][4];
#pragma unroll
    for (int i = 0; i < 4; ++i)
#pragma unroll
        for (int e = 0; e < 4; ++e) acc[i][e] = (f32x4){0.f, 0.f, 0.f, 0.f};
    float mrun = -1e30f, lpart = 0.f;
    const int* pt = (const int*)A.in[I_PT] + sb * NPAGES + chunk * 8;
    for (int pg = 0; pg < 8; ++pg) {
        const float* page = INF(I_CACHE) + (size_t)pt[pg] * (PAGESZ * KVW);
        for (int kc = 0; kc < 4; ++kc) {
            const float* kb = page + (size_t)(32 * kc) * KVW;
            f32x4 st[2];
#pragma unroll
            for (int t = 0; t < 2; ++t) {
                const float* rp = kb + (size_t)(16 * t + c) * KVW + 8 * q;
                f32x4 s4 = {0.f, 0.f, 0.f, 0.f};
#pragma unroll
                for (int s = 0; s < 9; ++s) {
                    const f32x4 x0 = *(const f32x4*)(rp + 32 * s), x1 = *(const f32x4*)(rp + 32 * s + 4);
                    u32x4 w; w[0] = pk_bf16(x0[0], x0[1]); w[1] = pk_bf16(x0[2], x0[3]); w[2] = pk_bf16(x1[0], x1[1]); w[3] = pk_bf16(x1[2], x1[3]);
                    s4 = __builtin_amdgcn_mfma_f32_16x16x32_bf16(__builtin_bit_cast(bf16x8, w), qb[s], s4, 0, 0, 0);
                }
                st[t] = s4;
            }
            float mx = fmaxf(fmaxf(fmaxf(st[0][0], st[0][1]), fmaxf(st[0][2], st[0][3])), fmaxf(fmaxf(st[1][0], st[1][1]), fmaxf(st[1][2], st[1][3])));
            mx = fmaxf(mx, __shfl_xor(mx, 16)); mx = fmaxf(mx, __shfl_xor(mx, 32));
            const float mnew = fmaxf(mrun, mx), alpha = exp2f(mrun - mnew);
            mrun = mnew;
            f32x4 p0, p1; float ps = 0.f;
#pragma unroll
            for (int r = 0; r < 4; ++r) { p0[r] = exp2f(st[0][r] - mnew); p1[r] = exp2f(st[1][r] - mnew); ps += p0[r] + p1[r]; }
            lpart = lpart * alpha + ps;
            u32x4 pw; pw[0] = pk_bf16(p0[0], p0[1]); pw[1] = pk_bf16(p0[2], p0[3]); pw[2] = pk_bf16(p1[0], p1[1]); pw[3] = pk_bf16(p1[2], p1[3]);
            const bf16x8 pa = __builtin_bit_cast(bf16x8, pw);
            f32x4 al;
#pragma unroll
            for (int r = 0; r < 4; ++r) al[r] = __shfl(alpha, (4 * q + r) & 7);
#pragma unroll
            for (int blk = 0; blk < 4; ++blk) {
                f32x4 x[8];
#pragma unroll
                for (int t = 0; t < 2; ++t)
#pragma unroll
                    for (int r = 0; r < 4; ++r) x[4 * t + r] = *(const f32x4*)(kb + (size_t)(16 * t + 4 * q + r) * KVW + 64 * blk + 4 * c);
#pragma unroll
                for (int e = 0; e < 4; ++e) {
                    u32x4 w; w[0] = pk_bf16(x[0][e], x[1][e]); w[1] = pk_bf16(x[2][e], x[3][e]); w[2] = pk_bf16(x[4][e], x[5][e]); w[3] = pk_bf16(x[6][e], x[7][e]);
                    acc[blk][e] = __builtin_amdgcn_mfma_f32_16x16x32_bf16(pa, __builtin_bit_cast(bf16x8, w), acc[blk][e] * al, 0, 0, 0);
                }
            }
        }
    }
    float lsum = lpart; lsum += __shfl_xor(lsum, 16); lsum += __shfl_xor(lsum, 32);
    float* part = WSP(float, WS_PART) + (size_t)item * (8 * 260);
    if (q < 2) {
#pragma unroll
        for (int blk = 0; blk < 4; ++blk)
#pragma unroll
            for (int e = 0; e < 4; ++e)
#pragma unroll
                for (int r = 0; r < 4; ++r) part[(4 * q + r) * 260 + 64 * blk + 4 * c + e] = acc[blk][e][r];
    }
    if (q == 0 && c < 8) { part[c * 260 + 256] = mrun; part[c * 260 + 257] = lsum; }
}
__device__ __forceinline__ void p4_scan_decode(const Args& A) {
    const int tid = threadIdx.x, lane = tid & 63, wid = __builtin_amdgcn_readfirstlane(tid >> 6), G = gridDim.x;
    if (wid < 4) {
        for (int s = blockIdx.x * 4 + wid; s < 1024; s += G * 4) scan_sample_step(A, s, lane);
        for (int s = blockIdx.x * 4 + wid; s < 1024; s += G * 4) scan_prompt(A, s, lane);
    } else {
        for (int it = blockIdx.x * 4 + (wid - 4); it < 1024; it += G * 4) decode_item(A, it, lane);
    }
}

__device__ __forceinline__ void p5a_post(const Args& A, LAS unsigned char* lds) {
    const int tid = threadIdx.x, lane = tid & 63, wid = tid >> 6, G = gridDim.x;
    for (int row = blockIdx.x * NWAVES + wid; row < MROWS; row += G * NWAVES) {
        bf16_t* o = WSP(bf16_t, WS_ORW) + (size_t)row * 512 + lane * 8;
        if (row >= ROW_PAD || (row >= ROW_META && row < ROW_SAMP)) { *(u32x4*)o = (u32x4){0u, 0u, 0u, 0u}; continue; }
        const size_t ro = (size_t)row * 512 + lane * 8;
        f32x4 y[2], r[2], k[2], v[2];
#pragma unroll
        for (int i = 0; i < 2; ++i) { y[i] = *(const f32x4*)(WSP(float, WS_Y) + ro + 4 * i); r[i] = *(const f32x4*)(WSP(float, WS_ZR) + ro + 4 * i); k[i] = *(const f32x4*)(WSP(float, WS_K2) + ro + 4 * i); v[i] = *(const f32x4*)(WSP(float, WS_ZV) + ro + 4 * i); }
        float s1 = 0.f, rk = 0.f;
#pragma unroll
        for (int i = 0; i < 2; ++i) { const f32x4 rkw = *(const f32x4*)(INF(I_RK) + lane * 8 + 4 * i);
            for (int e = 0; e < 4; ++e) { s1 += y[i][e]; rk += r[i][e] * k[i][e] * rkw[e]; } }
        s1 += __shfl_xor(s1, 1); s1 += __shfl_xor(s1, 2); s1 += __shfl_xor(s1, 4);
        rk += __shfl_xor(rk, 1); rk += __shfl_xor(rk, 2); rk += __shfl_xor(rk, 4);
        const float mean = s1 * (1.0f / 64.0f);
        float s2 = 0.f;
#pragma unroll
        for (int i = 0; i < 2; ++i) for (int e = 0; e < 4; ++e) { const float d = y[i][e] - mean; s2 += d * d; }
        s2 += __shfl_xor(s2, 1); s2 += __shfl_xor(s2, 2); s2 += __shfl_xor(s2, 4);
        const float rstd = rsqrtf(s2 * (1.0f / 64.0f) + GN_EPS);
        const u32x4 gw = *(const u32x4*)(WSP(bf16_t, WS_GB) + ro);
        f32x4 out[2];
#pragma unroll
        for (int i = 0; i < 2; ++i) { const f32x4 lw = *(const f32x4*)(INF(I_LNW) + lane * 8 + 4 * i), lb = *(const f32x4*)(INF(I_LNB) + lane * 8 + 4 * i);
            for (int e = 0; e < 4; ++e) { const unsigned g2 = gw[2 * i + (e >> 1)]; const float g = __uint_as_float((e & 1) ? (g2 & 0xffff0000u) : (g2 << 16));
                out[i][e] = ((y[i][e] - mean) * rstd * lw[e] + lb[e] + rk * v[i][e]) * g; } }
        const u32x2 a = pk4(out[0]), b2 = pk4(out[1]);
        *(u32x4*)o = (u32x4){a.x, a.y, b2.x, b2.y};
    }
    LAS float* ol = (LAS float*)lds;
    for (int sb = blockIdx.x; sb < DECB; sb += G) {
        const int h = tid >> 6, c4 = (tid & 63) * 4;
        const float* kvs = A.out + OUT_KVS + (size_t)sb * KVW;
        const bf16_t* qf = WSP(bf16_t, WS_QF) + ((size_t)sb * 8 + h) * 288;
        float sp = 0.f;
        { const u32x2 qw = *(const u32x2*)(qf + c4); const f32x4 kv = *(const f32x4*)(kvs + c4);
          sp = __uint_as_float(qw.x << 16) * kv[0] + __uint_as_float(qw.x & 0xffff0000u) * kv[1] + __uint_as_float(qw.y << 16) * kv[2] + __uint_as_float(qw.y & 0xffff0000u) * kv[3];
          if (lane < 32) sp += bf2f(qf[256 + lane]) * kvs[256 + lane]; }
        const float sself = wave_sum(sp);
        const float* part = WSP(float, WS_PART) + (size_t)(sb * 8) * (8 * 260) + h * 260;
        float M = sself;
#pragma unroll
        for (int i = 0; i < 8; ++i) M = fmaxf(M, part[(size_t)i * (8 * 260) + 256]);
        const float wself = exp2f(sself - M);
        float L = wself; f32x4 o = *(const f32x4*)(kvs + c4) * wself;
#pragma unroll
        for (int i = 0; i < 8; ++i) { const float* pi = part + (size_t)i * (8 * 260); const float w = exp2f(pi[256] - M); L += pi[257] * w; o += *(const f32x4*)(pi + c4) * w; }
        const float invL = 1.0f / L;
        __syncthreads();
        ol[h * 256 + c4] = o[0] * invL; ol[h * 256 + c4 + 1] = o[1] * invL; ol[h * 256 + c4 + 2] = o[2] * invL; ol[h * 256 + c4 + 3] = o[3] * invL;
        __syncthreads();
        { const int hv = tid, hh = hv >> 6; const float* wv = INF(I_WUV) + hv; float s = 0.f;
#pragma unroll 8
          for (int cc = 0; cc < 256; ++cc) s += ol[hh * 256 + cc] * wv[(size_t)cc * 512];
          WSP(bf16_t, WS_O)[(size_t)(ROW_SAMP + sb) * 512 + hv] = f2bf(s); }
    }
    for (int i = blockIdx.x * NTHREADS + tid; i < (MROWS - MMAIN) * 512; i += G * NTHREADS) {
        const int row = MMAIN + i / 512; if (row < ROW_SAMP || row >= ROW_PAD) WSP(bf16_t, WS_O)[(size_t)MMAIN * 512 + i] = 0;
    }
}

__device__ __forceinline__ void p9_final(const Args& A) {
    const int tid = threadIdx.x, lane = tid & 63, wid = tid >> 6, G = gridDim.x;
    for (int row = blockIdx.x * NWAVES + wid; row < ROW_PAD; row += G * NWAVES) {
        float* o;
        if (row < MMAIN) o = A.out + OUT_YP + (size_t)row * DM;
        else if (row >= ROW_SAMP) o = A.out + OUT_YS + (size_t)(row - ROW_SAMP) * DM;
        else continue;
        const float rs = rsqrtf(WSP(float, WS_SSQ2)[row] * (1.0f / DM) + NORM_EPS);
        const float* x = WSP(float, WS_X2) + (size_t)row * DM;
#pragma unroll
        for (int i = 0; i < 4; ++i) *(f32x4*)(o + i * 256 + lane * 4) = *(const f32x4*)(x + i * 256 + lane * 4) * rs * *(const f32x4*)(INF(I_GFINAL) + i * 256 + lane * 4);
    }
}

#ifndef MK_LAUNCHES
#define MK_LAUNCHES 1
#endif
constexpr int NPHASES = 11;
constexpr int CW_BAR = 0;

__global__ void __launch_bounds__(NTHREADS, 2) mk_fwd(Args A) {
    extern __shared__ __attribute__((aligned(16))) unsigned char lds_raw[];
    LAS unsigned char* lds = (LAS unsigned char*)lds_raw;
    volatile LAS unsigned* misc = (volatile LAS unsigned*)(lds + LDS_MISC);
    const int tid = threadIdx.x;
    if (tid < 64) misc[tid] = 0u;
    __syncthreads();
    const int lo = A.ph_lo, hi = A.ph_hi;
    XcdBarrier bar; bar.bar = WSP(unsigned, WS_CTL) + CW_BAR; bar.x = 0; bar.st = nullptr;
    if (hi - lo > 1) bar = xcd_barrier_post(WSP(unsigned, WS_CTL) + CW_BAR, misc + 8);
#ifndef PH_MASK
#define PH_MASK 0x7ff
#endif
#define IN(k) (((PH_MASK >> (k)) & 1) && lo <= (k) && (k) < hi)
#define SEAM(k) do { if (IN(k) && IN((k) + 1)) xcd_barrier(bar); } while (0)
    const int G = gridDim.x, cid = blockIdx.x;

    if (IN(0)) { p0_prologue(A, lds); }
    SEAM(0);
    if (IN(1)) {
        pg8::Gemm g{WSP(bf16_t, WS_XB), WSP(bf16_t, WS_WIN), MROWS, INPAD, DM}; pg8::StaticOrder S; S.init(MROWS, INPAD, G, cid);
        EpiG1 E{WSP(float, WS_ZS), WSP(float, WS_RW), WSP(bf16_t, WS_GATE)};
        pg8::gemm_phase<EpiG1, pg8::StaticOrder, false, false>(lds, g, S, E);
    }
    SEAM(1);
    if (IN(2)) { p2a_rows(A); }
    SEAM(2);
    if (IN(3)) {
#ifndef P3SEL
#define P3SEL 15
#endif
        if (P3SEL & 1) {
            pg8::Gemm g{WSP(bf16_t, WS_CKV), WSP(bf16_t, WS_WKV), MROWS, 1024, 256}; pg8::StaticOrder S; S.init(MROWS, 1024, G, cid);
            EpiKV E{WSP(bf16_t, WS_KN), WSP(bf16_t, WS_VT)};
            pg8::gemm_phase<EpiKV, pg8::StaticOrder, false, false>(lds, g, S, E);
        }
        if (P3SEL & 2) {
            pg8::Gemm g{WSP(bf16_t, WS_LIN), WSP(bf16_t, WS_WLORA), MROWS, 1536, 256}; pg8::StaticOrder S; S.init(MROWS, 1536, G, cid);
            EpiLora E{INF(I_W0), INF(I_A0), INF(I_KA), WSP(float, WS_ZK), WSP(float, WS_KKN), WSP(float, WS_DEC), WSP(float, WS_K2), WSP(float, WS_B2), WSP(bf16_t, WS_GB)};
            pg8::gemm_phase<EpiLora, pg8::StaticOrder, false, false>(lds, g, S, E);
        }
        if (P3SEL & 4) {
            pg8::Gemm g{WSP(bf16_t, WS_QN), WSP(bf16_t, WS_WUQ), MROWS, 768, 384}; pg8::StaticOrder S; S.init(MROWS, 768, G, cid);
            EpiQ E{WSP(bf16_t, WS_Q), WSP(bf16_t, WS_QF), WSP(float, WS_ROPE)};
            pg8::gemm_phase<EpiQ, pg8::StaticOrder, false, false>(lds, g, S, E);
        }
        if (P3SEL & 8) {
            pg8::Gemm g{WSP(bf16_t, WS_QN) + (size_t)ROW_META * 384, WSP(bf16_t, WS_WQABS), 256, 2048, 384}; pg8::StaticOrder S; S.init(256, 2048, G, cid);
            EpiQabs E{WSP(bf16_t, WS_QF)};
            pg8::gemm_phase<EpiQabs, pg8::StaticOrder, false, false>(lds, g, S, E);
        }
    }
    SEAM(3);
    if (IN(4)) { p3_attention(A); p4_scan_decode(A); }
    SEAM(4);
    if (IN(5)) { p5a_post(A, lds); }
    SEAM(5);
    if (IN(6)) {
        {   pg8::Gemm g{WSP(bf16_t, WS_O), WSP(bf16_t, WS_WOM), MROWS, 1024, 512}; pg8::StaticOrder S; S.init(MROWS, 1024, G, cid);
            EpiG4 E{WSP(bf16_t, WS_GATE), WSP(bf16_t, WS_MRG)};
            pg8::gemm_phase<EpiG4, pg8::StaticOrder, false, false>(lds, g, S, E); }
        {   pg8::Gemm g{WSP(bf16_t, WS_ORW), WSP(bf16_t, WS_WOR), MROWS, 1024, 512}; pg8::StaticOrder S; S.init(MROWS, 1024, G, cid);
            EpiG5 E{WSP(bf16_t, WS_GATE), WSP(bf16_t, WS_MRG)};
            pg8::gemm_phase<EpiG5, pg8::StaticOrder, false, false>(lds, g, S, E); }
    }
    SEAM(6);
    if (IN(7)) {
        pg8::Gemm g{WSP(bf16_t, WS_MRG), WSP(bf16_t, WS_WOUT), MROWS, 1024, 1024}; pg8::StaticOrder S; S.init(MROWS, 1024, G, cid);
        EpiG6 E{XSrc{INF(I_XP), INF(I_META), INF(I_XS)}, WSP(float, WS_X1), WSP(bf16_t, WS_X1B), WSP(float, WS_SSQ1)};
        pg8::gemm_phase<EpiG6, pg8::StaticOrder, false, false>(lds, g, S, E);
    }
    SEAM(7);
    if (IN(8)) {
        pg8::Gemm g{WSP(bf16_t, WS_X1B), WSP(bf16_t, WS_WUP), MROWS, DFF, 1024}; pg8::StaticOrder S; S.init(MROWS, DFF, G, cid);
        EpiG7 E{WSP(float, WS_SSQ1), WSP(bf16_t, WS_ACT)};
        pg8::gemm_phase<EpiG7, pg8::StaticOrder, false, false>(lds, g, S, E);
    }
    SEAM(8);
    if (IN(9)) {
        pg8::Gemm g{WSP(bf16_t, WS_ACT), WSP(bf16_t, WS_WDN), MROWS, 1024, DFF}; pg8::StaticOrder S; S.init(MROWS, 1024, G, cid);
        EpiG8 E{WSP(float, WS_X1), WSP(float, WS_X2), WSP(float, WS_SSQ2)};
        pg8::gemm_phase<EpiG8, pg8::StaticOrder, false, false>(lds, g, S, E);
    }
    SEAM(9);
    if (IN(10)) { p9_final(A); }
#undef IN
#undef SEAM
}

extern "C" void kernel_launch(void* const* d_in, const int* in_sizes, int n_in, void* d_out, int out_size, void* d_ws, size_t ws_size, hipStream_t stream) {
    static int grid = 0;
    if (grid == 0) {
        if (n_in != N_IN || (size_t)out_size != OUT_END || ws_size < WS_END) { fprintf(stderr, "kernel_launch: unexpected sizes: n_in %d out %d (want %zu) ws %zu (want %zu)\n", n_in, out_size, (size_t)OUT_END, ws_size, (size_t)WS_END); grid = -1; return; }
        int dev = 0, cus = 0, per_cu = 0;
        if (hipGetDevice(&dev) != hipSuccess || hipDeviceGetAttribute(&cus, hipDeviceAttributeMultiprocessorCount, dev) != hipSuccess) { grid = -1; return; }
        if (hipFuncSetAttribute((const void*)mk_fwd, hipFuncAttributeMaxDynamicSharedMemorySize, LDS_BYTES) != hipSuccess) { fprintf(stderr, "kernel_launch: hipFuncSetAttribute failed\n"); grid = -1; return; }
        if (hipOccupancyMaxActiveBlocksPerMultiprocessor(&per_cu, (const void*)mk_fwd, NTHREADS, LDS_BYTES) != hipSuccess || per_cu < 1) { fprintf(stderr, "kernel_launch: occupancy query says %d\n", per_cu); }
        (void)hipGetLastError();
        grid = cus;
    }
    if (grid < 0) return;
    (void)hipMemsetAsync(d_ws, 0, WS_ZERO_END, stream);
    Args a{};
    for (int i = 0; i < N_IN; ++i) a.in[i] = d_in[i];
    a.out = (float*)d_out; a.ws = (unsigned char*)d_ws;
#if MK_LAUNCHES == 1
    a.ph_lo = 0; a.ph_hi = NPHASES;
    hipLaunchKernelGGL(mk_fwd, dim3(grid), dim3(NTHREADS), LDS_BYTES, stream, a);
#else
    for (int ph = 0; ph < NPHASES; ++ph) { a.ph_lo = ph; a.ph_hi = ph + 1; hipLaunchKernelGGL(mk_fwd, dim3(grid), dim3(NTHREADS), LDS_BYTES, stream, a); }
#endif
}
```

Measured before the change: 2.309 ms.

## Pack RWKV scan operands per head, stream via LDS DMA, add skinny decode GEMMs

Instead of writing r, decay, k2, kkn, b2 and v to separate row-major buffers, the epilogues now write them into one interleaved per-(batch, head, time) record buffer. Meta-token rows are replicated across batches. The prompt scan streams these records into a per-wave LDS ring with global_load_lds DMA, and the decode attention stages q in LDS. The output-projection, merge and MLP GEMMs now cover only the main prompt rows, and the 128 decode rows go through a separate skinny MFMA GEMM path. REP_* debug loop macros are also added. The aim is fewer scattered strided loads in the latency-bound scan and less wasted compute padding 256-row tiles for the decode rows, at the cost of a larger workspace, replicated writes and more LDS.

```diff
diff --git a/kernel.hip b/kernel.hip
--- a/kernel.hip
+++ b/kernel.hip
@@ -237,7 +237,7 @@
 constexpr float NORM_EPS = 1e-6f, GN_EPS = 64e-5f;
 constexpr float QSCALE = 0.10206207261596577f * 1.4426950408889634f;
 constexpr int NTHREADS = 512, NWAVES = 8;
-constexpr int LDS_RING = 131072, LDS_MISC = LDS_RING, LDS_BYTES = LDS_RING + 1024;
+constexpr int LDS_RING = 131072, LDS_DECQ = 122880  , LDS_MISC = 144384, LDS_BYTES = LDS_MISC + 1024;
 
 constexpr size_t al256(size_t x) { return (x + 255) & ~(size_t)255; }
 constexpr size_t WS_CTL   = 0;
@@ -262,14 +262,12 @@
 constexpr size_t WS_QN    = WS_GATE  + (size_t)MROWS * 2048 * 2;
 constexpr size_t WS_CKV   = WS_QN    + (size_t)MROWS * 384 * 2;
 constexpr size_t WS_LIN   = WS_CKV   + (size_t)MROWS * 256 * 2;
-constexpr size_t WS_ZR    = WS_LIN   + (size_t)MROWS * 256 * 2;
-constexpr size_t WS_ZK    = WS_ZR    + (size_t)MROWS * 512 * 4;
-constexpr size_t WS_ZV    = WS_ZK    + (size_t)MROWS * 512 * 4;
-constexpr size_t WS_KKN   = WS_ZV    + (size_t)MROWS * 512 * 4;
-constexpr size_t WS_DEC   = WS_KKN   + (size_t)MROWS * 512 * 4;
-constexpr size_t WS_K2    = WS_DEC   + (size_t)MROWS * 512 * 4;
-constexpr size_t WS_B2    = WS_K2    + (size_t)MROWS * 512 * 4;
-constexpr size_t WS_Y     = WS_B2    + (size_t)MROWS * 512 * 4;
+constexpr size_t WS_ZK    = WS_LIN   + (size_t)MROWS * 256 * 2;
+constexpr size_t SCN_TOTAL = (size_t)64 * TPOS * 384;
+constexpr size_t SCN_BSTRIDE = (size_t)8 * TPOS * 384;
+constexpr size_t WS_SCN   = WS_ZK    + (size_t)MROWS * 512 * 4;
+constexpr size_t WS_B2    = WS_SCN   + (SCN_TOTAL + (size_t)1024 * 384) * 4;
+constexpr size_t WS_Y     = WS_B2;
 constexpr size_t WS_GB    = WS_Y     + (size_t)MROWS * 512 * 4;
 constexpr size_t WS_KN    = WS_GB    + (size_t)MROWS * 512 * 2;
 constexpr size_t WS_KR    = WS_KN    + (size_t)NBATCH * KPITCH * 512 * 2;
@@ -335,6 +333,13 @@
     if (row < ROW_SAMP) return row - ROW_META;
     if (row < ROW_PAD) return ROPE_SAMP;
     return 0;
+}
+
+__device__ __forceinline__ size_t scn_base(int row, int h, int& ncopies) {
+    if (row < MMAIN) { ncopies = 1; return ((size_t)((row >> 11) * 8 + h) * TPOS + NMETA + (row & (SEQ - 1))) * 384; }
+    if (row < ROW_SAMP) { ncopies = NBATCH; return ((size_t)h * TPOS + (row - ROW_META)) * 384; }
+    if (row < ROW_PAD) { ncopies = 1; return SCN_TOTAL + (size_t)((row - ROW_SAMP) * 8 + h) * 384; }
+    ncopies = 0; return 0;
 }
 
 __device__ __forceinline__ int win_cmap(int n) {
@@ -472,7 +477,7 @@
 };
 struct EpiLora {
     static constexpr bool PERM = false, AFTER_DRAIN = false;
-    const float* w0; const float* a0; const float* k_a; const float* zk; const float* kkn; float* dec; float* k2; float* b2; bf16_t* gb;
+    const float* w0; const float* a0; const float* k_a; const float* zk; float* scn; bf16_t* gb;
     __device__ __forceinline__ void operator()(const f32x4 (&acc)[2][2][4][2], const Unit& u, int wr, int wc, int fr, int fq) const {
         EPI_ROWS_BEGIN
             EPI_COLS_BEGIN
@@ -480,14 +485,18 @@
                     const f32x4 w = *(const f32x4*)(w0 + col); f32x4 d;
 #pragma unroll
                     for (int e = 0; e < 4; ++e) d[e] = __expf(-0.6065306597126334f * sigmoidf_(w[e] + v[e]));
-                    *(f32x4*)(dec + (size_t)row * 512 + col) = d;
+                    int nc; const size_t sb = scn_base(row, col >> 6, nc) + 1 * 64 + (col & 63);
+                    for (int i = 0; i < nc; ++i) *(f32x4*)(scn + sb + i * SCN_BSTRIDE) = d;
                 } else if (u.pn < 4) {
                     const int c = col - 512;
-                    const f32x4 a0v = *(const f32x4*)(a0 + c), kav = *(const f32x4*)(k_a + c), zkv = *(const f32x4*)(zk + (size_t)row * 512 + c), nk = *(const f32x4*)(kkn + (size_t)row * 512 + c);
-                    f32x4 ko, bo;
-#pragma unroll
-                    for (int e = 0; e < 4; ++e) { const float a = sigmoidf_(a0v[e] + v[e]); ko[e] = zkv[e] * (1.0f + (a - 1.0f) * kav[e]); bo[e] = -nk[e] * a; }
-                    *(f32x4*)(k2 + (size_t)row * 512 + c) = ko; *(f32x4*)(b2 + (size_t)row * 512 + c) = bo;
+                    int nc; const size_t sb = scn_base(row, c >> 6, nc) + (c & 63);
+                    if (nc > 0) {
+                        const f32x4 a0v = *(const f32x4*)(a0 + c), kav = *(const f32x4*)(k_a + c), zkv = *(const f32x4*)(zk + (size_t)row * 512 + c), nk = *(const f32x4*)(scn + sb + 3 * 64);
+                        f32x4 ko, bo;
+#pragma unroll
+                        for (int e = 0; e < 4; ++e) { const float a = sigmoidf_(a0v[e] + v[e]); ko[e] = zkv[e] * (1.0f + (a - 1.0f) * kav[e]); bo[e] = -nk[e] * a; }
+                        for (int i = 0; i < nc; ++i) { *(f32x4*)(scn + sb + i * SCN_BSTRIDE + 2 * 64) = ko; *(f32x4*)(scn + sb + i * SCN_BSTRIDE + 4 * 64) = bo; }
+                    }
                 } else {
                     *(u32x2*)(gb + (size_t)row * 512 + (col - 1024)) = pk4(v);
                 }
@@ -657,15 +666,19 @@
                 const f32x4 cc = *(const f32x4*)(c + col), pp = prev ? *(const f32x4*)(prev + col) : (f32x4){0.f, 0.f, 0.f, 0.f}, mm = *(const f32x4*)(mu + col);
                 const f32x4 zz = cc + (pp - cc) * mm;
                 if (shout) *(f32x4*)(shout + col) = cc;
-                if (j < 2) *(f32x4*)(WSP(float, WS_ZR) + (size_t)row * 512 + col) = zz;
-                else if (j < 4) {
-                    const int c2 = col - 512;
-                    *(f32x4*)(WSP(float, WS_ZK) + (size_t)row * 512 + c2) = zz;
-                    const f32x4 kk = zz * *(const f32x4*)(INF(I_KK) + c2);
-                    const float ss = row16_sum(kk[0] * kk[0] + kk[1] * kk[1] + kk[2] * kk[2] + kk[3] * kk[3]);
-                    const float inv = -1.0f / fmaxf(sqrtf(ss), 1e-12f);
-                    *(f32x4*)(WSP(float, WS_KKN) + (size_t)row * 512 + c2) = kk * inv;
-                } else if (j < 6) *(f32x4*)(WSP(float, WS_ZV) + (size_t)row * 512 + (col - 1024)) = zz;
+                if (j < 6) {
+                    const int cw = col & 511, hd = cw >> 6, wi = cw & 63;
+                    int nc; const size_t sbase = scn_base(row, hd, nc) + wi; float* scn = WSP(float, WS_SCN);
+                    if (j < 2) { for (int i = 0; i < nc; ++i) *(f32x4*)(scn + sbase + i * SCN_BSTRIDE) = zz; }
+                    else if (j < 4) {
+                        *(f32x4*)(WSP(float, WS_ZK) + (size_t)row * 512 + cw) = zz;
+                        const f32x4 kk = zz * *(const f32x4*)(INF(I_KK) + cw);
+                        const float ss = row16_sum(kk[0] * kk[0] + kk[1] * kk[1] + kk[2] * kk[2] + kk[3] * kk[3]);
+                        const float inv = -1.0f / fmaxf(sqrtf(ss), 1e-12f);
+                        const f32x4 nk = kk * inv;
+                        for (int i = 0; i < nc; ++i) *(f32x4*)(scn + sbase + i * SCN_BSTRIDE + 3 * 64) = nk;
+                    } else { for (int i = 0; i < nc; ++i) *(f32x4*)(scn + sbase + i * SCN_BSTRIDE + 5 * 64) = zz; }
+                }
                 else {
                     f32x4 o;
                     if (lane < 16) { for (int e = 0; e < 4; ++e) o[e] = tanhf(zz[e]); }
@@ -755,129 +768,153 @@
 
 __device__ __forceinline__ void scan_sample_step(const Args& A, int slot, int lane) {
     const int sb = slot >> 3, h = slot & 7, rho = lane >> 4, kq = lane & 15, row = ROW_SAMP + sb;
-    const size_t vo = (size_t)row * 512 + h * 64;
-    const f32x4 rr = *(const f32x4*)(WSP(float, WS_ZR) + vo + 4 * kq), ww = *(const f32x4*)(WSP(float, WS_DEC) + vo + 4 * kq), kk = *(const f32x4*)(WSP(float, WS_K2) + vo + 4 * kq),
-                aa = *(const f32x4*)(WSP(float, WS_KKN) + vo + 4 * kq), bb = *(const f32x4*)(WSP(float, WS_B2) + vo + 4 * kq);
+    const float* rec = WSP(float, WS_SCN) + SCN_TOTAL + (size_t)slot * 384;
+    const f32x4 rr = *(const f32x4*)(rec + 4 * kq), ww = *(const f32x4*)(rec + 64 + 4 * kq), kk = *(const f32x4*)(rec + 128 + 4 * kq),
+                aa = *(const f32x4*)(rec + 192 + 4 * kq), bb = *(const f32x4*)(rec + 256 + 4 * kq);
     const float* s0 = INF(I_SWKV) + (size_t)slot * 4096; float* s1 = A.out + OUT_WKVS + (size_t)slot * 4096;
 #pragma unroll 4
     for (int i = 0; i < 16; ++i) {
         const int v = 4 * i + rho;
         f32x4 S = *(const f32x4*)(s0 + v * 64 + 4 * kq);
-        const float vv = WSP(float, WS_ZV)[vo + v];
+        const float vv = rec[320 + v];
         const float sa = row16_sum(S[0] * aa[0] + S[1] * aa[1] + S[2] * aa[2] + S[3] * aa[3]);
         S = S * ww + sa * bb + vv * kk;
         const float y = row16_sum(S[0] * rr[0] + S[1] * rr[1] + S[2] * rr[2] + S[3] * rr[3]);
         *(f32x4*)(s1 + v * 64 + 4 * kq) = S;
-        if (kq == 0) WSP(float, WS_Y)[vo + v] = y;
-    }
-}
-__device__ __forceinline__ void scan_prompt(const Args& A, int slot, int lane) {
+        if (kq == 0) WSP(float, WS_Y)[(size_t)row * 512 + h * 64 + v] = y;
+    }
+}
+constexpr int SCAN_RING_BYTES = 5 * 6144;
+struct ScanRegs { f32x4 r, w, k, a, b; float v; };
+__device__ __forceinline__ void scan_prompt(const Args& A, int slot, int lane, int wid, LAS unsigned char* lds) {
     const int bh = slot >> 4, rg = slot & 15, b = bh >> 3, h = bh & 7, rho = lane >> 4, kq = lane & 15, v = 4 * rg + rho;
-    const float* pr = WSP(float, WS_ZR) + h * 64 + 4 * kq; const float* pw = WSP(float, WS_DEC) + h * 64 + 4 * kq; const float* pk = WSP(float, WS_K2) + h * 64 + 4 * kq;
-    const float* pa = WSP(float, WS_KKN) + h * 64 + 4 * kq; const float* pb = WSP(float, WS_B2) + h * 64 + 4 * kq; const float* pv = WSP(float, WS_ZV) + h * 64 + v;
+    LAS unsigned char* ring = lds + wid * SCAN_RING_BYTES;
+    const char* gsrc = (const char*)(WSP(float, WS_SCN) + (size_t)bh * TPOS * 384) + lane * 16;
     float* py = WSP(float, WS_Y) + h * 64 + v;
+    constexpr int NCH = TPOS / 4;
+#define SCAN_DMA(chunk, sl) do { _Pragma("unroll") for (int _i = 0; _i < 6; ++_i) \
+        __builtin_amdgcn_global_load_lds((const unsigned*)(gsrc + (size_t)(chunk) * 6144 + _i * 1024), (LAS unsigned*)(ring + (sl) * 6144 + _i * 1024), 16, 0, 0); } while (0)
+#define SCAN_READ(dst, sl, idx) do { const LAS unsigned char* _p = ring + (sl) * 6144 + (idx) * 1536; \
+        dst.r = *(const LAS f32x4*)(_p + kq * 16); dst.w = *(const LAS f32x4*)(_p + 256 + kq * 16); dst.k = *(const LAS f32x4*)(_p + 512 + kq * 16); \
+        dst.a = *(const LAS f32x4*)(_p + 768 + kq * 16); dst.b = *(const LAS f32x4*)(_p + 1024 + kq * 16); dst.v = *(const LAS float*)(_p + 1280 + v * 4); } while (0)
+    SCAN_DMA(0, 0); SCAN_DMA(1, 1); SCAN_DMA(2, 2); SCAN_DMA(3, 3);
+    asm volatile("s_waitcnt vmcnt(18)" ::: "memory");
     f32x4 S = {0.f, 0.f, 0.f, 0.f};
-    f32x4 R[4], W[4], K[4], Aa[4], Bb[4]; float V[4];
-    auto rowof = [&](int t) -> size_t { return (size_t)(t < NMETA ? ROW_META + t : b * SEQ + (t - NMETA)) * 512; };
-#pragma unroll
-    for (int i = 0; i < 4; ++i) { const size_t ro = rowof(i); R[i] = *(const f32x4*)(pr + ro); W[i] = *(const f32x4*)(pw + ro); K[i] = *(const f32x4*)(pk + ro); Aa[i] = *(const f32x4*)(pa + ro); Bb[i] = *(const f32x4*)(pb + ro); V[i] = pv[ro]; }
-    for (int t0 = 0; t0 < TPOS; t0 += 4) {
-        f32x4 Rn[4], Wn[4], Kn[4], An[4], Bn[4]; float Vn[4];
-        const int tn = (t0 + 4 < TPOS) ? t0 + 4 : t0;
-#pragma unroll
-        for (int i = 0; i < 4; ++i) { const size_t ro = rowof(tn + i); Rn[i] = *(const f32x4*)(pr + ro); Wn[i] = *(const f32x4*)(pw + ro); Kn[i] = *(const f32x4*)(pk + ro); An[i] = *(const f32x4*)(pa + ro); Bn[i] = *(const f32x4*)(pb + ro); Vn[i] = pv[ro]; }
+    ScanRegs cur, nxt;
+    SCAN_READ(cur, 0, 0);
+    int sl = 0;
+    for (int j = 0; j < NCH; ++j) {
+        { const int cn = (j + 4 < NCH) ? j + 4 : NCH - 1; const int sn = (sl == 0) ? 4 : sl - 1; SCAN_DMA(cn, sn); }
+        const int sl1 = (sl == 4) ? 0 : sl + 1;
+        float ysel = 0.f;
 #pragma unroll
         for (int i = 0; i < 4; ++i) {
-            const float sa = row16_sum(S[0] * Aa[i][0] + S[1] * Aa[i][1] + S[2] * Aa[i][2] + S[3] * Aa[i][3]);
-            S = S * W[i] + sa * Bb[i] + V[i] * K[i];
-            const float y = row16_sum(S[0] * R[i][0] + S[1] * R[i][1] + S[2] * R[i][2] + S[3] * R[i][3]);
-            if (kq == 0) py[rowof(t0 + i)] = y;
-        }
-#pragma unroll
-        for (int i = 0; i < 4; ++i) { R[i] = Rn[i]; W[i] = Wn[i]; K[i] = Kn[i]; Aa[i] = An[i]; Bb[i] = Bn[i]; V[i] = Vn[i]; }
-    }
+            if (i == 3) { asm volatile("s_waitcnt vmcnt(18)" ::: "memory"); SCAN_READ(nxt, sl1, 0); }
+            else SCAN_READ(nxt, sl, i + 1);
+            const float sa = row16_sum(S[0] * cur.a[0] + S[1] * cur.a[1] + S[2] * cur.a[2] + S[3] * cur.a[3]);
+            S = S * cur.w + sa * cur.b + cur.v * cur.k;
+            const float y = row16_sum(S[0] * cur.r[0] + S[1] * cur.r[1] + S[2] * cur.r[2] + S[3] * cur.r[3]);
+            if (kq == i) ysel = y;
+            cur = nxt;
+        }
+        if (kq < 4) { const int t = 4 * j + kq; py[(size_t)(t < NMETA ? ROW_META + t : b * SEQ + (t - NMETA)) * 512] = ysel; }
+        sl = sl1;
+    }
+    asm volatile("s_waitcnt vmcnt(0)" ::: "memory");
     *(f32x4*)(A.out + OUT_WKVP + ((size_t)bh * 64 + v) * 64 + 4 * kq) = S;
-}
-
-__device__ __forceinline__ void decode_item(const Args& A, int item, int lane) {
+#undef SCAN_DMA
+#undef SCAN_READ
+}
+
+__device__ __forceinline__ void decode_item(const Args& A, int item, int lane, LAS unsigned char* qlds) {
     const int sb = item >> 3, chunk = item & 7, c = lane & 15, q = lane >> 4;
-    bf16x8 qb[9];
     {
-        const bf16_t* qp = WSP(bf16_t, WS_QF) + ((size_t)sb * 8 + (c & 7)) * 288 + 8 * q;
-#pragma unroll
-        for (int s = 0; s < 9; ++s) { bf16x8 t = *(const bf16x8*)(qp + 32 * s); if (c >= 8) { for (int e = 0; e < 8; ++e) t[e] = 0; } qb[s] = t; }
-    }
-    f32x4 acc[4][4];
-#pragma unroll
-    for (int i = 0; i < 4; ++i)
-#pragma unroll
-        for (int e = 0; e < 4; ++e) acc[i][e] = (f32x4){0.f, 0.f, 0.f, 0.f};
+        const bf16_t* qg = WSP(bf16_t, WS_QF) + (size_t)sb * 8 * 288;
+#pragma unroll
+        for (int i = 0; i < 5; ++i) { const int o = (i * 64 + lane) * 16; if (o < 4608) *(LAS u32x4*)(qlds + o) = *(const u32x4*)((const char*)qg + o); }
+        if (lane < 36) *(LAS u32x4*)(qlds + 4608 + lane * 16) = (u32x4){0u, 0u, 0u, 0u};
+    }
+    const LAS unsigned char* qrd = qlds + (c < 8 ? c : 8) * 576 + q * 16;
+    bf16x8 sel0, sel1;
+#pragma unroll
+    for (int e = 0; e < 8; ++e) { sel0[e] = (q == (c >> 3) && e == (c & 7)) ? (short)0x3F80 : (short)0; sel1[e] = (q == 2 + (c >> 3) && e == (c & 7)) ? (short)0x3F80 : (short)0; }
+    f32x4 acc[16];
+#pragma unroll
+    for (int i = 0; i < 16; ++i) acc[i] = (f32x4){0.f, 0.f, 0.f, 0.f};
     float mrun = -1e30f, lpart = 0.f;
     const int* pt = (const int*)A.in[I_PT] + sb * NPAGES + chunk * 8;
-    for (int pg = 0; pg < 8; ++pg) {
-        const float* page = INF(I_CACHE) + (size_t)pt[pg] * (PAGESZ * KVW);
-        for (int kc = 0; kc < 4; ++kc) {
-            const float* kb = page + (size_t)(32 * kc) * KVW;
-            f32x4 st[2];
-#pragma unroll
-            for (int t = 0; t < 2; ++t) {
-                const float* rp = kb + (size_t)(16 * t + c) * KVW + 8 * q;
-                f32x4 s4 = {0.f, 0.f, 0.f, 0.f};
-#pragma unroll
-                for (int s = 0; s < 9; ++s) {
-                    const f32x4 x0 = *(const f32x4*)(rp + 32 * s), x1 = *(const f32x4*)(rp + 32 * s + 4);
-                    u32x4 w; w[0] = pk_bf16(x0[0], x0[1]); w[1] = pk_bf16(x0[2], x0[3]); w[2] = pk_bf16(x1[0], x1[1]); w[3] = pk_bf16(x1[2], x1[3]);
-                    s4 = __builtin_amdgcn_mfma_f32_16x16x32_bf16(__builtin_bit_cast(bf16x8, w), qb[s], s4, 0, 0, 0);
-                }
-                st[t] = s4;
-            }
-            float mx = fmaxf(fmaxf(fmaxf(st[0][0], st[0][1]), fmaxf(st[0][2], st[0][3])), fmaxf(fmaxf(st[1][0], st[1][1]), fmaxf(st[1][2], st[1][3])));
-            mx = fmaxf(mx, __shfl_xor(mx, 16)); mx = fmaxf(mx, __shfl_xor(mx, 32));
-            const float mnew = fmaxf(mrun, mx), alpha = exp2f(mrun - mnew);
-            mrun = mnew;
-            f32x4 p0, p1; float ps = 0.f;
-#pragma unroll
-            for (int r = 0; r < 4; ++r) { p0[r] = exp2f(st[0][r] - mnew); p1[r] = exp2f(st[1][r] - mnew); ps += p0[r] + p1[r]; }
-            lpart = lpart * alpha + ps;
-            u32x4 pw; pw[0] = pk_bf16(p0[0], p0[1]); pw[1] = pk_bf16(p0[2], p0[3]); pw[2] = pk_bf16(p1[0], p1[1]); pw[3] = pk_bf16(p1[2], p1[3]);
-            const bf16x8 pa = __builtin_bit_cast(bf16x8, pw);
+    f32x4 X[18];
+    const size_t lane_off = (size_t)c * KVW + 8 * q;
+#define DEC_LOAD(ptr) do { _Pragma("unroll") for (int _s = 0; _s < 9; ++_s) { X[2 * _s] = *(const f32x4*)((ptr) + 32 * _s); X[2 * _s + 1] = *(const f32x4*)((ptr) + 32 * _s + 4); } } while (0)
+    const float* page = INF(I_CACHE) + (size_t)pt[0] * (PAGESZ * KVW);
+    DEC_LOAD(page + lane_off);
+    asm volatile("" ::: "memory");
+    for (int tile = 0; tile < 64; ++tile) {
+        bf16x8 C[9];
+#pragma unroll
+        for (int s = 0; s < 9; ++s) { u32x4 w; w[0] = pk_bf16(X[2 * s][0], X[2 * s][1]); w[1] = pk_bf16(X[2 * s][2], X[2 * s][3]); w[2] = pk_bf16(X[2 * s + 1][0], X[2 * s + 1][1]); w[3] = pk_bf16(X[2 * s + 1][2], X[2 * s + 1][3]); C[s] = __builtin_bit_cast(bf16x8, w); }
+        asm volatile("" ::: "memory");
+        {
+            const int tn = (tile + 1 < 64) ? tile + 1 : tile;
+            const float* pg = INF(I_CACHE) + (size_t)pt[tn >> 3] * (PAGESZ * KVW) + (size_t)((tn & 7) * 16) * KVW;
+            DEC_LOAD(pg + lane_off);
+        }
+        asm volatile("" ::: "memory");
+        f32x4 st = {0.f, 0.f, 0.f, 0.f};
+#pragma unroll
+        for (int s = 0; s < 9; ++s) st = __builtin_amdgcn_mfma_f32_16x16x32_bf16(C[s], *(const LAS bf16x8*)(qrd + 64 * s), st, 0, 0, 0);
+        float mx = fmaxf(fmaxf(st[0], st[1]), fmaxf(st[2], st[3]));
+        mx = fmaxf(mx, __shfl_xor(mx, 16)); mx = fmaxf(mx, __shfl_xor(mx, 32));
+        const float mnew = fmaxf(mrun, mx), alpha = exp2f(mrun - mnew);
+        mrun = mnew;
+        f32x4 p; float ps = 0.f;
+#pragma unroll
+        for (int r = 0; r < 4; ++r) { p[r] = exp2f(st[r] - mnew); ps += p[r]; }
+        lpart = lpart * alpha + ps;
+        u32x4 pw; pw[0] = pk_bf16(p[0], p[1]); pw[1] = pk_bf16(p[2], p[3]); pw[2] = 0u; pw[3] = 0u;
+        const bf16x8 pa = __builtin_bit_cast(bf16x8, pw);
+        if (__any(alpha != 1.0f)) {
             f32x4 al;
 #pragma unroll
             for (int r = 0; r < 4; ++r) al[r] = __shfl(alpha, (4 * q + r) & 7);
 #pragma unroll
-            for (int blk = 0; blk < 4; ++blk) {
-                f32x4 x[8];
-#pragma unroll
-                for (int t = 0; t < 2; ++t)
-#pragma unroll
-                    for (int r = 0; r < 4; ++r) x[4 * t + r] = *(const f32x4*)(kb + (size_t)(16 * t + 4 * q + r) * KVW + 64 * blk + 4 * c);
-#pragma unroll
-                for (int e = 0; e < 4; ++e) {
-                    u32x4 w; w[0] = pk_bf16(x[0][e], x[1][e]); w[1] = pk_bf16(x[2][e], x[3][e]); w[2] = pk_bf16(x[4][e], x[5][e]); w[3] = pk_bf16(x[6][e], x[7][e]);
-                    acc[blk][e] = __builtin_amdgcn_mfma_f32_16x16x32_bf16(pa, __builtin_bit_cast(bf16x8, w), acc[blk][e] * al, 0, 0, 0);
-                }
-            }
-        }
-    }
+            for (int g = 0; g < 16; ++g) acc[g] *= al;
+        }
+#pragma unroll
+        for (int s = 0; s < 8; ++s) {
+            const f32x4 z4 = {0.f, 0.f, 0.f, 0.f};
+            const f32x4 t0 = __builtin_amdgcn_mfma_f32_16x16x32_bf16(C[s], sel0, z4, 0, 0, 0);
+            const f32x4 t1 = __builtin_amdgcn_mfma_f32_16x16x32_bf16(C[s], sel1, z4, 0, 0, 0);
+            u32x4 b0; b0[0] = pk_bf16(t0[0], t0[1]); b0[1] = pk_bf16(t0[2], t0[3]); b0[2] = 0u; b0[3] = 0u;
+            u32x4 b1; b1[0] = pk_bf16(t1[0], t1[1]); b1[1] = pk_bf16(t1[2], t1[3]); b1[2] = 0u; b1[3] = 0u;
+            acc[2 * s] = __builtin_amdgcn_mfma_f32_16x16x32_bf16(pa, __builtin_bit_cast(bf16x8, b0), acc[2 * s], 0, 0, 0);
+            acc[2 * s + 1] = __builtin_amdgcn_mfma_f32_16x16x32_bf16(pa, __builtin_bit_cast(bf16x8, b1), acc[2 * s + 1], 0, 0, 0);
+        }
+    }
+#undef DEC_LOAD
     float lsum = lpart; lsum += __shfl_xor(lsum, 16); lsum += __shfl_xor(lsum, 32);
     float* part = WSP(float, WS_PART) + (size_t)item * (8 * 260);
     if (q < 2) {
 #pragma unroll
-        for (int blk = 0; blk < 4; ++blk)
-#pragma unroll
-            for (int e = 0; e < 4; ++e)
-#pragma unroll
-                for (int r = 0; r < 4; ++r) part[(4 * q + r) * 260 + 64 * blk + 4 * c + e] = acc[blk][e][r];
+        for (int g = 0; g < 16; ++g)
+#pragma unroll
+            for (int r = 0; r < 4; ++r) part[(4 * q + r) * 260 + 16 * g + c] = acc[g][r];
     }
     if (q == 0 && c < 8) { part[c * 260 + 256] = mrun; part[c * 260 + 257] = lsum; }
 }
-__device__ __forceinline__ void p4_scan_decode(const Args& A) {
+__device__ __forceinline__ void p4_scan_decode(const Args& A, LAS unsigned char* lds) {
     const int tid = threadIdx.x, lane = tid & 63, wid = __builtin_amdgcn_readfirstlane(tid >> 6), G = gridDim.x;
     if (wid < 4) {
         for (int s = blockIdx.x * 4 + wid; s < 1024; s += G * 4) scan_sample_step(A, s, lane);
-        for (int s = blockIdx.x * 4 + wid; s < 1024; s += G * 4) scan_prompt(A, s, lane);
+#ifndef REP_S
+#define REP_S 1
+#endif
+        for (int r = 0; r < REP_S; ++r) for (int s = blockIdx.x * 4 + wid; s < 1024; s += G * 4) scan_prompt(A, s, lane, wid, lds);
     } else {
-        for (int it = blockIdx.x * 4 + (wid - 4); it < 1024; it += G * 4) decode_item(A, it, lane);
+#ifndef REP_D
+#define REP_D 1
+#endif
+        for (int r = 0; r < REP_D; ++r) for (int it = blockIdx.x * 4 + (wid - 4); it < 1024; it += G * 4) decode_item(A, it, lane, lds + LDS_DECQ + (wid - 4) * 5184);
     }
 }
 
@@ -887,9 +924,10 @@
         bf16_t* o = WSP(bf16_t, WS_ORW) + (size_t)row * 512 + lane * 8;
         if (row >= ROW_PAD || (row >= ROW_META && row < ROW_SAMP)) { *(u32x4*)o = (u32x4){0u, 0u, 0u, 0u}; continue; }
         const size_t ro = (size_t)row * 512 + lane * 8;
+        int ncop; const float* rec = WSP(float, WS_SCN) + scn_base(row, lane >> 3, ncop) + (lane & 7) * 8;
         f32x4 y[2], r[2], k[2], v[2];
 #pragma unroll
-        for (int i = 0; i < 2; ++i) { y[i] = *(const f32x4*)(WSP(float, WS_Y) + ro + 4 * i); r[i] = *(const f32x4*)(WSP(float, WS_ZR) + ro + 4 * i); k[i] = *(const f32x4*)(WSP(float, WS_K2) + ro + 4 * i); v[i] = *(const f32x4*)(WSP(float, WS_ZV) + ro + 4 * i); }
+        for (int i = 0; i < 2; ++i) { y[i] = *(const f32x4*)(WSP(float, WS_Y) + ro + 4 * i); r[i] = *(const f32x4*)(rec + 4 * i); k[i] = *(const f32x4*)(rec + 128 + 4 * i); v[i] = *(const f32x4*)(rec + 320 + 4 * i); }
         float s1 = 0.f, rk = 0.f;
 #pragma unroll
         for (int i = 0; i < 2; ++i) { const f32x4 rkw = *(const f32x4*)(INF(I_RK) + lane * 8 + 4 * i);
@@ -943,6 +981,53 @@
     }
 }
 
+template <int KS, class Epi>
+__device__ __forceinline__ void skinny_gemm(const bf16_t* A_, const bf16_t* Bt, int N, int K, const Epi& E, LAS unsigned char* lds) {
+    constexpr int MT = 8 / KS, MG = 8 / MT;
+    const int tid = threadIdx.x, lane = tid & 63, wid = __builtin_amdgcn_readfirstlane(tid >> 6), c = lane & 15, q = lane >> 4;
+    const int n_items = (N >> 4) * MG, kw = K / KS;
+    for (int it = blockIdx.x; it < n_items; it += gridDim.x) {
+        const int nt = it / MG, mg = it - nt * MG, mtl = wid % MT, ks = wid / MT, mt = mg * MT + mtl;
+        const bf16_t* ap = A_ + (size_t)(mt * 16 + c) * K + ks * kw + 8 * q;
+        const bf16_t* bp = Bt + (size_t)(nt * 16 + c) * K + ks * kw + 8 * q;
+        f32x4 acc = {0.f, 0.f, 0.f, 0.f};
+#pragma unroll 8
+        for (int k = 0; k < kw; k += 32) acc = __builtin_amdgcn_mfma_f32_16x16x32_bf16(*(const bf16x8*)(ap + k), *(const bf16x8*)(bp + k), acc, 0, 0, 0);
+        if (KS > 1) {
+            *(LAS f32x4*)(lds + wid * 1024 + lane * 16) = acc;
+            __syncthreads();
+            if (ks == 0) {
+#pragma unroll
+                for (int s = 1; s < KS; ++s) acc += *(const LAS f32x4*)(lds + (s * MT + mtl) * 1024 + lane * 16);
+            }
+            __syncthreads();
+        }
+        if (ks == 0) E(acc, mt * 16 + 4 * q, nt * 16 + c, c);
+    }
+}
+struct SkG4 { const bf16_t* gate; bf16_t* mrg;
+    __device__ __forceinline__ void operator()(const f32x4& acc, int sr0, int col, int) const {
+#pragma unroll
+        for (int r = 0; r < 4; ++r) { const size_t row = ROW_SAMP + sr0 + r; mrg[row * 1024 + col] = f2bf(acc[r] * bf2f(gate[row * 2048 + col])); } } };
+struct SkG5 { const bf16_t* gate; bf16_t* mrg;
+    __device__ __forceinline__ void operator()(const f32x4& acc, int sr0, int col, int) const {
+#pragma unroll
+        for (int r = 0; r < 4; ++r) { const size_t row = ROW_SAMP + sr0 + r; mrg[row * 1024 + col] = f2bf(bf2f(mrg[row * 1024 + col]) + acc[r] * bf2f(gate[row * 2048 + 1024 + col])); } } };
+struct SkG6 { const float* xs; float* x1; bf16_t* x1b; float* ssq;
+    __device__ __forceinline__ void operator()(const f32x4& acc, int sr0, int col, int) const {
+#pragma unroll
+        for (int r = 0; r < 4; ++r) { const size_t row = ROW_SAMP + sr0 + r; const float o = xs[(size_t)(sr0 + r) * DM + col] + acc[r];
+            x1[row * 1024 + col] = o; x1b[row * 1024 + col] = f2bf(o); const float ss = row16_sum(o * o); if ((threadIdx.x & 15) == 0) atomicAdd(ssq + row, ss); } } };
+struct SkG7 { const float* ssq; bf16_t* act;
+    __device__ __forceinline__ void operator()(const f32x4& acc, int sr0, int col, int) const {
+#pragma unroll
+        for (int r = 0; r < 4; ++r) { const size_t row = ROW_SAMP + sr0 + r; const float t = fmaxf(acc[r] * rsqrtf(ssq[row] * (1.0f / DM) + NORM_EPS), 0.f); act[row * DFF + col] = f2bf(t * t); } } };
+struct SkG8 { const float* x1; float* x2; float* ssq;
+    __device__ __forceinline__ void operator()(const f32x4& acc, int sr0, int col, int) const {
+#pragma unroll
+        for (int r = 0; r < 4; ++r) { const size_t row = ROW_SAMP + sr0 + r; const float o = x1[row * 1024 + col] + acc[r];
+            x2[row * 1024 + col] = o; const float ss = row16_sum(o * o); if ((threadIdx.x & 15) == 0) atomicAdd(ssq + row, ss); } } };
+
 __device__ __forceinline__ void p9_final(const Args& A) {
     const int tid = threadIdx.x, lane = tid & 63, wid = tid >> 6, G = gridDim.x;
     for (int row = blockIdx.x * NWAVES + wid; row < ROW_PAD; row += G * NWAVES) {
@@ -959,6 +1044,15 @@
 
 #ifndef MK_LAUNCHES
 #define MK_LAUNCHES 1
+#endif
+#ifndef REP_A
+#define REP_A 1
+#endif
+#ifndef REP_B
+#define REP_B 1
+#endif
+#ifndef REP_T
+#define REP_T 1
 #endif
 constexpr int NPHASES = 11;
 constexpr int CW_BAR = 0;
@@ -980,15 +1074,18 @@
 #define SEAM(k) do { if (IN(k) && IN((k) + 1)) xcd_barrier(bar); } while (0)
     const int G = gridDim.x, cid = blockIdx.x;
 
-    if (IN(0)) { p0_prologue(A, lds); }
+    if (IN(0)) { for (int r = 0; r < REP_T; ++r) p0_prologue(A, lds); }
     SEAM(0);
     if (IN(1)) {
         pg8::Gemm g{WSP(bf16_t, WS_XB), WSP(bf16_t, WS_WIN), MROWS, INPAD, DM}; pg8::StaticOrder S; S.init(MROWS, INPAD, G, cid);
         EpiG1 E{WSP(float, WS_ZS), WSP(float, WS_RW), WSP(bf16_t, WS_GATE)};
-        pg8::gemm_phase<EpiG1, pg8::StaticOrder, false, false>(lds, g, S, E);
+#ifndef REP_G1
+#define REP_G1 1
+#endif
+        for (int r = 0; r < REP_G1; ++r) pg8::gemm_phase<EpiG1, pg8::StaticOrder, false, false>(lds, g, S, E);
     }
     SEAM(1);
-    if (IN(2)) { p2a_rows(A); }
+    if (IN(2)) { for (int r = 0; r < REP_T; ++r) p2a_rows(A); }
     SEAM(2);
     if (IN(3)) {
 #ifndef P3SEL
@@ -1001,7 +1098,7 @@
         }
         if (P3SEL & 2) {
             pg8::Gemm g{WSP(bf16_t, WS_LIN), WSP(bf16_t, WS_WLORA), MROWS, 1536, 256}; pg8::StaticOrder S; S.init(MROWS, 1536, G, cid);
-            EpiLora E{INF(I_W0), INF(I_A0), INF(I_KA), WSP(float, WS_ZK), WSP(float, WS_KKN), WSP(float, WS_DEC), WSP(float, WS_K2), WSP(float, WS_B2), WSP(bf16_t, WS_GB)};
+            EpiLora E{INF(I_W0), INF(I_A0), INF(I_KA), WSP(float, WS_ZK), WSP(float, WS_SCN), WSP(bf16_t, WS_GB)};
             pg8::gemm_phase<EpiLora, pg8::StaticOrder, false, false>(lds, g, S, E);
         }
         if (P3SEL & 4) {
@@ -1016,38 +1113,46 @@
         }
     }
     SEAM(3);
-    if (IN(4)) { p3_attention(A); p4_scan_decode(A); }
+    if (IN(4)) { for (int r = 0; r < REP_A; ++r) p3_attention(A); for (int r = 0; r < REP_B; ++r) p4_scan_decode(A, lds); }
     SEAM(4);
-    if (IN(5)) { p5a_post(A, lds); }
+    if (IN(5)) { for (int r = 0; r < REP_T; ++r) p5a_post(A, lds); }
     SEAM(5);
     if (IN(6)) {
-        {   pg8::Gemm g{WSP(bf16_t, WS_O), WSP(bf16_t, WS_WOM), MROWS, 1024, 512}; pg8::StaticOrder S; S.init(MROWS, 1024, G, cid);
+        {   pg8::Gemm g{WSP(bf16_t, WS_O), WSP(bf16_t, WS_WOM), MMAIN, 1024, 512}; pg8::StaticOrder S; S.init(MMAIN, 1024, G, cid);
             EpiG4 E{WSP(bf16_t, WS_GATE), WSP(bf16_t, WS_MRG)};
             pg8::gemm_phase<EpiG4, pg8::StaticOrder, false, false>(lds, g, S, E); }
-        {   pg8::Gemm g{WSP(bf16_t, WS_ORW), WSP(bf16_t, WS_WOR), MROWS, 1024, 512}; pg8::StaticOrder S; S.init(MROWS, 1024, G, cid);
+        {   pg8::Gemm g{WSP(bf16_t, WS_ORW), WSP(bf16_t, WS_WOR), MMAIN, 1024, 512}; pg8::StaticOrder S; S.init(MMAIN, 1024, G, cid);
             EpiG5 E{WSP(bf16_t, WS_GATE), WSP(bf16_t, WS_MRG)};
             pg8::gemm_phase<EpiG5, pg8::StaticOrder, false, false>(lds, g, S, E); }
+        skinny_gemm<4>(WSP(bf16_t, WS_O) + (size_t)ROW_SAMP * 512, WSP(bf16_t, WS_WOM), 1024, 512, SkG4{WSP(bf16_t, WS_GATE), WSP(bf16_t, WS_MRG)}, lds);
+        skinny_gemm<4>(WSP(bf16_t, WS_ORW) + (size_t)ROW_SAMP * 512, WSP(bf16_t, WS_WOR), 1024, 512, SkG5{WSP(bf16_t, WS_GATE), WSP(bf16_t, WS_MRG)}, lds);
     }
     SEAM(6);
     if (IN(7)) {
-        pg8::Gemm g{WSP(bf16_t, WS_MRG), WSP(bf16_t, WS_WOUT), MROWS, 1024, 1024}; pg8::StaticOrder S; S.init(MROWS, 1024, G, cid);
+        pg8::Gemm g{WSP(bf16_t, WS_MRG), WSP(bf16_t, WS_WOUT), MMAIN, 1024, 1024}; pg8::StaticOrder S; S.init(MMAIN, 1024, G, cid);
         EpiG6 E{XSrc{INF(I_XP), INF(I_META), INF(I_XS)}, WSP(float, WS_X1), WSP(bf16_t, WS_X1B), WSP(float, WS_SSQ1)};
         pg8::gemm_phase<EpiG6, pg8::StaticOrder, false, false>(lds, g, S, E);
+        skinny_gemm<4>(WSP(bf16_t, WS_MRG) + (size_t)ROW_SAMP * 1024, WSP(bf16_t, WS_WOUT), 1024, 1024, SkG6{INF(I_XS), WSP(float, WS_X1), WSP(bf16_t, WS_X1B), WSP(float, WS_SSQ1)}, lds);
     }
     SEAM(7);
     if (IN(8)) {
-        pg8::Gemm g{WSP(bf16_t, WS_X1B), WSP(bf16_t, WS_WUP), MROWS, DFF, 1024}; pg8::StaticOrder S; S.init(MROWS, DFF, G, cid);
+        pg8::Gemm g{WSP(bf16_t, WS_X1B), WSP(bf16_t, WS_WUP), MMAIN, DFF, 1024}; pg8::StaticOrder S; S.init(MMAIN, DFF, G, cid);
         EpiG7 E{WSP(float, WS_SSQ1), WSP(bf16_t, WS_ACT)};
-        pg8::gemm_phase<EpiG7, pg8::StaticOrder, false, false>(lds, g, S, E);
+#ifndef REP_G7
+#define REP_G7 1
+#endif
+        for (int r = 0; r < REP_G7; ++r) pg8::gemm_phase<EpiG7, pg8::StaticOrder, false, false>(lds, g, S, E);
+        skinny_gemm<1>(WSP(bf16_t, WS_X1B) + (size_t)ROW_SAMP * 1024, WSP(bf16_t, WS_WUP), DFF, 1024, SkG7{WSP(float, WS_SSQ1), WSP(bf16_t, WS_ACT)}, lds);
     }
     SEAM(8);
     if (IN(9)) {
-        pg8::Gemm g{WSP(bf16_t, WS_ACT), WSP(bf16_t, WS_WDN), MROWS, 1024, DFF}; pg8::StaticOrder S; S.init(MROWS, 1024, G, cid);
+        pg8::Gemm g{WSP(bf16_t, WS_ACT), WSP(bf16_t, WS_WDN), MMAIN, 1024, DFF}; pg8::StaticOrder S; S.init(MMAIN, 1024, G, cid);
         EpiG8 E{WSP(float, WS_X1), WSP(float, WS_X2), WSP(float, WS_SSQ2)};
         pg8::gemm_phase<EpiG8, pg8::StaticOrder, false, false>(lds, g, S, E);
+        skinny_gemm<4>(WSP(bf16_t, WS_ACT) + (size_t)ROW_SAMP * DFF, WSP(bf16_t, WS_WDN), 1024, DFF, SkG8{WSP(float, WS_X1), WSP(float, WS_X2), WSP(float, WS_SSQ2)}, lds);
     }
     SEAM(9);
-    if (IN(10)) { p9_final(A); }
+    if (IN(10)) { for (int r = 0; r < REP_T; ++r) p9_final(A); }
 #undef IN
 #undef SEAM
 }
```

Result: faster. 1.877 ms (-18.7%).
